# Kernel optimization log

Hardware: AMD Instinct MI355X
Metric: run time of the kernel (lower is better)

## Reference

```python
"""Hybrid diffusion / flow-matching backbone: DEPTH layers of a parallel-branch trunk, run for
(i) a context pass over x_prompt and (ii) one denoising step over x_sample, sharing all weights.

Per layer (sandwich RMSNorm + adaLN modulation on both sub-layers):
  h   = RMSNorm_pre(x) * (1 + scale1) + shift1            (c for latents, learned c_ctx for context)
  one combined input projection h @ w_in -> [q | k | v | fourier | u,v | gate_a | gate_f | gate_c]
  A: 2-D neighbourhood attention (8 heads x 128): latent query -> min(8,ROWS) x 16 clamped grid
     window of latent keys + ALL context keys in one softmax, learned per-head 2-D relative bias
     on the window; context query -> all context keys (no position)
  B: Fourier mixing (4 channel groups x 128): Re(2-D DFT over (positions, group channels))
  C: chunked spatial gating (4 groups x 128): u * (W_s RMSNorm(v) + b) in chunks of 128 positions
  merge: sum_i sigmoid(gate_i) * (branch_i @ w_br_i)  (D_MODEL wide), then @ w_out
  x  += gate1 * RMSNorm_post(mixer)
  x  += gate2 * RMSNorm_post(squared-ReLU MLP(RMSNorm_pre(x) * (1 + scale2) + shift2))

Inputs:
  x_prompt (BATCH, SEQ, D_MODEL)               context tokens of new requests
  x_sample (DEC_BATCH, DEC_SEQ, D_MODEL)       noisy latent tokens (grid DEC_SEQ//GRID_W x GRID_W)
  cache_k, cache_v (DEC_BATCH, DEPTH, PAST_LEN, N_HEADS_A, HEAD_DIM)  cached context keys / values
  c (DEC_BATCH, D_MODEL), c_ctx (D_MODEL,)     conditioning vectors
  weights stacked with leading DEPTH dim
Output tuple:
  y_prompt    (BATCH, SEQ, D_MODEL)
  y_sample    (DEC_BATCH, DEC_SEQ, D_MODEL)
  new_cache_k (BATCH, DEPTH, SEQ, N_HEADS_A, HEAD_DIM)
  new_cache_v (BATCH, DEPTH, SEQ, N_HEADS_A, HEAD_DIM)
"""
import math, functools
import jax, jax.numpy as jnp
from jax import lax

D_MODEL = 2048
BATCH = 32
SEQ = 256
DEPTH = 4
DEC_BATCH = 2
DEC_SEQ = 1024
PAST_LEN = 512

GRID_W = 64
HEAD_DIM = 128
N_HEADS_A = 8
W_A = N_HEADS_A * HEAD_DIM
GROUP_DIM = 128
N_GROUPS_F = 4
W_F = N_GROUPS_F * GROUP_DIM
N_GROUPS_C = 4
W_C = N_GROUPS_C * GROUP_DIM
CHUNK = 128
MAX_WIN_R = 8
WIN_C = 16
QBLK = 128
D_FF = 4 * D_MODEL
N_MOD = 6
IN_WIDTH = 3 * W_A + W_F + 2 * W_C + 3 * D_MODEL
RMS_EPS = 1e-6


def _rmsnorm(x, g):
    x32 = x.astype(jnp.float32)
    y = x32 * lax.rsqrt(jnp.mean(x32 * x32, axis=-1, keepdims=True) + RMS_EPS)
    return (y * g.astype(jnp.float32)).astype(x.dtype)


def _context_attention(q, k, v):
    B, S, H, hd = q.shape
    scale = 1.0 / math.sqrt(hd)
    qb = q.reshape(B, S // QBLK, QBLK, H, hd).transpose(1, 0, 2, 3, 4)

    def one_block(qi):
        s = jnp.einsum('bqhd,bkhd->bhqk', qi, k).astype(jnp.float32) * scale
        p = jax.nn.softmax(s, axis=-1).astype(v.dtype)
        return jnp.einsum('bhqk,bkhd->bqhd', p, v)

    o = lax.map(one_block, qb)
    return o.transpose(1, 0, 2, 3, 4).reshape(B, S, H * hd)


def _neighbourhood_attention(q, k, v, ck, cv, rpb):
    B, N, H, hd = q.shape
    rows = N // GRID_W
    win_r = min(MAX_WIN_R, rows)
    scale = 1.0 / math.sqrt(hd)
    r = jnp.arange(rows)
    r_start = jnp.clip(r - win_r // 2, 0, rows - win_r)
    row_idx = r_start[:, None] + jnp.arange(win_r)[None, :]
    qc = jnp.arange(GRID_W)
    c_start = jnp.clip(qc - WIN_C // 2, 0, GRID_W - WIN_C)
    kc = jnp.arange(GRID_W)
    col_valid = (kc[None, :] >= c_start[:, None]) & (kc[None, :] < c_start[:, None] + WIN_C)
    dr = row_idx - r[:, None] + (MAX_WIN_R - 1)
    dc = jnp.clip(kc[None, :] - qc[:, None], -(WIN_C - 1), WIN_C - 1) + (WIN_C - 1)
    bias = rpb[:, dr[:, None, :, None], dc[None, :, None, :]]
    bias = bias.transpose(1, 2, 0, 3, 4).astype(jnp.float32)

    qg = q.reshape(B, rows, GRID_W, H, hd)
    kg = k.reshape(B, rows, GRID_W, H, hd)
    vg = v.reshape(B, rows, GRID_W, H, hd)
    k_rows = kg[:, row_idx]
    v_rows = vg[:, row_idx]

    s_lat = jnp.einsum('brqhd,brikhd->brqhik', qg, k_rows).astype(jnp.float32) * scale + bias[None]
    s_lat = jnp.where(col_valid[None, None, :, None, None, :], s_lat, -jnp.inf)
    s_ctx = jnp.einsum('brqhd,blhd->brqhl', qg, ck).astype(jnp.float32) * scale
    n_lat = win_r * GRID_W
    s = jnp.concatenate([s_lat.reshape(B, rows, GRID_W, H, n_lat), s_ctx], axis=-1)
    p = jax.nn.softmax(s, axis=-1).astype(v.dtype)
    p_lat = p[..., :n_lat].reshape(B, rows, GRID_W, H, win_r, GRID_W)
    p_ctx = p[..., n_lat:]
    o = (jnp.einsum('brqhik,brikhd->brqhd', p_lat, v_rows)
         + jnp.einsum('brqhl,blhd->brqhd', p_ctx, cv))
    return o.reshape(B, N, H * hd)


def _fourier_mix(f):
    B, N, _ = f.shape
    fg = f.reshape(B, N, N_GROUPS_F, GROUP_DIM).astype(jnp.float32)
    y = jnp.fft.fft2(fg, axes=(1, 3), norm='ortho').real
    return y.astype(f.dtype).reshape(B, N, W_F)


def _spatial_gating(uv, g_sgu, w_sp, b_sp):
    B, N, _ = uv.shape
    uv = jax.nn.gelu(uv, approximate=False)
    u, v = jnp.split(uv, 2, axis=-1)
    v = _rmsnorm(v.reshape(B, N, N_GROUPS_C, GROUP_DIM), g_sgu)
    vc = v.reshape(B, N // CHUNK, CHUNK, N_GROUPS_C, GROUP_DIM)
    s = jnp.einsum('gpq,bcqgd->bcpgd', w_sp, vc) + b_sp.T[:, :, None]
    return u * s.reshape(B, N, W_C)


def _layer(x, mod, attend, w_in, w_br_a, w_br_f, w_br_c, w_out, g_sgu, w_sp, b_sp,
           g_pre_mix, g_post_mix, g_pre_mlp, g_post_mlp, w1, w2):
    sh1, sc1, gt1, sh2, sc2, gt2 = jnp.split(mod, N_MOD, axis=-1)
    B, N, _ = x.shape
    h = _rmsnorm(x, g_pre_mix) * (1.0 + sc1) + sh1
    proj = h @ w_in
    splits = (W_A, 2 * W_A, 3 * W_A, 3 * W_A + W_F, 3 * W_A + W_F + 2 * W_C,
              3 * W_A + W_F + 2 * W_C + D_MODEL, 3 * W_A + W_F + 2 * W_C + 2 * D_MODEL)
    q, k, v, f, uv, ga, gf, gc = jnp.split(proj, splits, axis=-1)
    q = q.reshape(B, N, N_HEADS_A, HEAD_DIM)
    k = k.reshape(B, N, N_HEADS_A, HEAD_DIM)
    v = v.reshape(B, N, N_HEADS_A, HEAD_DIM)
    o_a = attend(q, k, v)
    o_f = _fourier_mix(f)
    o_c = _spatial_gating(uv, g_sgu, w_sp, b_sp)
    merged = (jax.nn.sigmoid(ga) * (o_a @ w_br_a)
              + jax.nn.sigmoid(gf) * (o_f @ w_br_f)
              + jax.nn.sigmoid(gc) * (o_c @ w_br_c))
    x = x + gt1 * _rmsnorm(merged @ w_out, g_post_mix)
    h = _rmsnorm(x, g_pre_mlp) * (1.0 + sc2) + sh2
    ff = jnp.square(jax.nn.relu(h @ w1)) @ w2
    x = x + gt2 * _rmsnorm(ff, g_post_mlp)
    return x, k, v


def setup_inputs(seed: int = 0) -> dict:
    key = jax.random.key(seed)
    ks = jax.random.split(key, 32)

    def nrm(k, shape, scale):
        return jax.random.normal(k, shape, jnp.float32) * scale

    def gain(k, shape):
        return 1.0 + 0.02 * jax.random.normal(k, shape, jnp.float32)

    return {
        "x_prompt": nrm(ks[0], (BATCH, SEQ, D_MODEL), 1.0),
        "x_sample": nrm(ks[1], (DEC_BATCH, DEC_SEQ, D_MODEL), 1.0),
        "cache_k": nrm(ks[2], (DEC_BATCH, DEPTH, PAST_LEN, N_HEADS_A, HEAD_DIM), 1.0),
        "cache_v": nrm(ks[3], (DEC_BATCH, DEPTH, PAST_LEN, N_HEADS_A, HEAD_DIM), 1.0),
        "c": nrm(ks[4], (DEC_BATCH, D_MODEL), 1.0),
        "c_ctx": nrm(ks[5], (D_MODEL,), 1.0),
        "w_ada": nrm(ks[6], (DEPTH, D_MODEL, N_MOD * D_MODEL), 0.5 * D_MODEL ** -0.5),
        "b_ada": nrm(ks[7], (DEPTH, N_MOD * D_MODEL), 0.02),
        "g_pre_mix": gain(ks[8], (DEPTH, D_MODEL)),
        "g_post_mix": gain(ks[9], (DEPTH, D_MODEL)),
        "g_pre_mlp": gain(ks[10], (DEPTH, D_MODEL)),
        "g_post_mlp": gain(ks[11], (DEPTH, D_MODEL)),
        "w_in": nrm(ks[12], (DEPTH, D_MODEL, IN_WIDTH), D_MODEL ** -0.5),
        "rpb": nrm(ks[13], (DEPTH, N_HEADS_A, 2 * MAX_WIN_R - 1, 2 * WIN_C - 1), 0.5),
        "g_sgu": gain(ks[14], (DEPTH, N_GROUPS_C, GROUP_DIM)),
        "w_spatial": nrm(ks[15], (DEPTH, N_GROUPS_C, CHUNK, CHUNK), CHUNK ** -0.5),
        "b_spatial": gain(ks[16], (DEPTH, N_GROUPS_C, CHUNK)),
        "w_br_a": nrm(ks[17], (DEPTH, W_A, D_MODEL), W_A ** -0.5),
        "w_br_f": nrm(ks[18], (DEPTH, W_F, D_MODEL), W_F ** -0.5),
        "w_br_c": nrm(ks[19], (DEPTH, W_C, D_MODEL), W_C ** -0.5),
        "w_out": nrm(ks[20], (DEPTH, D_MODEL, D_MODEL), D_MODEL ** -0.5),
        "w_mlp1": nrm(ks[21], (DEPTH, D_MODEL, D_FF), D_MODEL ** -0.5),
        "w_mlp2": nrm(ks[22], (DEPTH, D_FF, D_MODEL), D_FF ** -0.5),
    }


def reference(x_prompt, x_sample, cache_k, cache_v, c, c_ctx, w_ada, b_ada,
              g_pre_mix, g_post_mix, g_pre_mlp, g_post_mlp, w_in, rpb, g_sgu,
              w_spatial, b_spatial, w_br_a, w_br_f, w_br_c, w_out, w_mlp1, w_mlp2):
    y_p = x_prompt
    y_s = x_sample
    silu_ctx = jax.nn.silu(c_ctx)
    silu_c = jax.nn.silu(c)
    new_k, new_v = [], []
    for l in range(DEPTH):
        shared = (w_in[l], w_br_a[l], w_br_f[l], w_br_c[l], w_out[l], g_sgu[l],
                  w_spatial[l], b_spatial[l], g_pre_mix[l], g_post_mix[l],
                  g_pre_mlp[l], g_post_mlp[l], w_mlp1[l], w_mlp2[l])
        mod_ctx = silu_ctx @ w_ada[l] + b_ada[l]
        mod_lat = (silu_c @ w_ada[l] + b_ada[l])[:, None, :]
        y_p, k_l, v_l = _layer(y_p, mod_ctx, _context_attention, *shared)
        new_k.append(k_l)
        new_v.append(v_l)
        attend_lat = functools.partial(_neighbourhood_attention, ck=cache_k[:, l],
                                       cv=cache_v[:, l], rpb=rpb[l])
        y_s, _, _ = _layer(y_s, mod_lat, attend_lat, *shared)
    new_cache_k = jnp.stack(new_k, axis=1)
    new_cache_v = jnp.stack(new_v, axis=1)
    return (y_p, y_s, new_cache_k, new_cache_v)
```

## Files before the change

### kernel.hip

```cpp
#include <hip/hip_runtime.h>
#include <cstdio>
#include <cstdint>

#ifndef MK_PER_PHASE
#define MK_PER_PHASE 0
#endif

#define LAS __attribute__((address_space(3)))
#define GAS __attribute__((address_space(1)))
typedef unsigned short bf16_t;
typedef short bf16x8 __attribute__((ext_vector_type(8)));
typedef short s16x4 __attribute__((ext_vector_type(4)));
typedef float f32x2 __attribute__((ext_vector_type(2)));
typedef float f32x4 __attribute__((ext_vector_type(4)));
typedef float f32x16 __attribute__((ext_vector_type(16)));
typedef unsigned u32x2 __attribute__((ext_vector_type(2)));
typedef unsigned u32x4 __attribute__((ext_vector_type(4)));

constexpr int D = 2048, M_CTX = 8192, M_LAT = 2048, M = M_CTX + M_LAT, DEPTH = 4;
constexpr int IN_W = 10752, D_FF = 8192, P2W = 7680;
constexpr int P2_F = 0, P2_U = 512, P2_V = 1024, P2_GA = 1536, P2_GF = 3584, P2_GC = 5632;
constexpr int OB_A = 0, OB_F = 1024, OB_C = 1536;
constexpr float RMS_EPS = 1e-6f;
constexpr size_t OUT_YS = (size_t)M_CTX * D, OUT_CK = (size_t)M * D, OUT_CV = OUT_CK + (size_t)32 * 4 * 256 * 1024;

constexpr size_t MiB = 1u << 20;
constexpr size_t WS_CTL = 0, CTL_BYTES = MiB;
constexpr size_t SZ_WIN = (size_t)IN_W * D * 2, SZ_WSQ = (size_t)D * D * 2, SZ_W1 = (size_t)D_FF * D * 2;
constexpr size_t WS_WIN = CTL_BYTES;
constexpr size_t WS_WBR = WS_WIN + 4 * SZ_WIN;
constexpr size_t WS_WOUT = WS_WBR + 4 * SZ_WSQ;
constexpr size_t WS_W1 = WS_WOUT + 4 * SZ_WSQ;
constexpr size_t WS_W2 = WS_W1 + 4 * SZ_W1;
constexpr size_t WS_TW256 = WS_W2 + 4 * SZ_W1;
constexpr size_t WS_TW1024 = WS_TW256 + 256 * 512 * 2;
constexpr size_t WS_WF = WS_TW1024 + 1024 * 2048 * 2;
constexpr size_t WS_WSP = WS_WF + 1024 * 512 * 2;
constexpr size_t WS_CK = WS_WSP + 4 * 4 * 128 * 128 * 2;
constexpr size_t WS_CV = WS_CK + (size_t)2 * 4 * 512 * 1024 * 2;
constexpr size_t WS_MOD = WS_CV + (size_t)2 * 4 * 512 * 1024 * 2;
constexpr size_t WS_H = ((WS_MOD + 4 * 3 * 12288 * 4) + 4095) & ~(size_t)4095;
constexpr size_t WS_QKV = WS_H + (size_t)M * D * 2;
constexpr size_t WS_P2 = WS_QKV + (size_t)3 * M * 1024 * 2;
constexpr size_t WS_FF1 = WS_QKV;
constexpr size_t WS_TT = WS_P2 + (size_t)M * P2W * 2;
constexpr size_t WS_TTL = WS_TT + (size_t)32 * 4 * 128 * 512 * 2;
constexpr size_t WS_OBR = WS_TT + (size_t)M * 1024 * 2;
constexpr size_t WS_MRG = WS_OBR + (size_t)M * D * 2;
constexpr size_t WS_MIX = WS_MRG + (size_t)M * D * 2;
constexpr size_t WS_END = WS_MIX + (size_t)M * D * 4;
static_assert((size_t)M * D_FF * 2 <= (size_t)3 * M * 1024 * 2 + (size_t)M * P2W * 2, "FF1 overlay fits");
constexpr int CW_BAR = 4096;

constexpr int RING_BYTES = 131072, MISC_OFF = RING_BYTES + 320, LDS_BYTES = 147456;

#define LDS_WAIT() asm volatile("s_waitcnt lgkmcnt(0)" ::: "memory")
#define VM_WAIT() asm volatile("s_waitcnt vmcnt(0)" ::: "memory")

__device__ __forceinline__ unsigned cvt_pk_bf16(float lo, float hi) { unsigned r; asm volatile("v_cvt_pk_bf16_f32 %0, %1, %2" : "=v"(r) : "v"(lo), "v"(hi)); return r; }
__device__ __forceinline__ float bf2f(unsigned short h) { return __uint_as_float((unsigned)h << 16); }
__device__ __forceinline__ float bflo(unsigned w) { return __uint_as_float(w << 16); }
__device__ __forceinline__ float bfhi(unsigned w) { return __uint_as_float(w & 0xffff0000u); }
__device__ __forceinline__ float shx(float v, int o, int lane) { return __int_as_float(__builtin_amdgcn_ds_bpermute((lane ^ o) << 2, __float_as_int(v))); }
__device__ __forceinline__ float wave_sum(float v, int lane) {
#pragma unroll
    for (int o = 1; o < 64; o <<= 1) v += shx(v, o, lane);
    return v;
}

namespace pg8 {
constexpr int BM = 256, BK = 64, HALF = 128, HTB = HALF * BK * 2, STAGE_BYTES = 8 * HTB, NXCD = 8, WGM = 8;
__host__ __device__ __forceinline__ int lds_byte(int r, int c) { const int st = (r >> 4) * 2 + (c >> 5), rr = r & 15, cc = c & 31, ob = rr * 64 + cc * 2; return st * 1024 + (ob ^ (((ob >> 9) & 1) << 5)); }
__host__ __device__ __forceinline__ void stage_rc(int b, int& R, int& C) { const int st = b / 1024, sb = b % 1024, swz = sb ^ (((sb >> 9) & 1) << 5); R = (st >> 1) * 16 + swz / 64; C = (st & 1) * 32 + (swz % 64) / 2; }
__host__ __device__ __forceinline__ int perm32(int rho) { const int n = rho >> 4, i = rho & 15; return 8 * (i >> 2) + 4 * n + (i & 3); }

struct Unit { int pm, pn; const char* a; const char* b; };
struct Dims { int lda, ldb, K; };

struct TileOrder {
    const char* A; const char* Bt; size_t tA, tB; int nM, nN, nwg, G, c;
    __device__ __forceinline__ void init(const void* A_, size_t lda, const void* Bt_, size_t ldb, int M_, int N_, int G_, int c_) {
        A = (const char*)A_; Bt = (const char*)Bt_; tA = (size_t)BM * lda * 2; tB = (size_t)BM * ldb * 2; nM = M_ / BM; nN = N_ / BM; nwg = nM * nN; G = G_; c = c_; }
    __device__ __forceinline__ bool next(int i, Unit& u) const {
        const long L = (long)i * G + c; if (c < 0 || L >= nwg) return false;
        int wgid = (int)L; { const int q = nwg / NXCD, r = nwg % NXCD, xcd = wgid % NXCD, off = wgid / NXCD; wgid = (xcd < r ? xcd * (q + 1) : r * (q + 1) + (xcd - r) * q) + off; }
        const int nig = WGM * nN, gid = wgid / nig, fm = gid * WGM, gsz = (nM - fm) < WGM ? (nM - fm) : WGM;
        u.pm = fm + ((wgid % nig) % gsz); u.pn = (wgid % nig) / gsz; u.a = A + (size_t)u.pm * tA; u.b = Bt + (size_t)u.pn * tB; return true;
    }
};
struct BatchOrder {
    const char* A; const char* Bt; size_t tA, tB, bB; int nM, nN, nB, G, c, rt0;
    __device__ __forceinline__ bool next(int i, Unit& u) const {
        const long L = (long)i * G + c; if (c < 0 || L >= (long)nB * nM * nN) return false;
        const int b = (int)L / (nM * nN), r = (int)L % (nM * nN), pm = r / nN, pn = r % nN;
        u.a = A + (size_t)pm * tA; u.b = Bt + (size_t)b * bB + (size_t)pn * tB; u.pm = rt0 + b * nM + pm; u.pn = pn; return true;
    }
};

__device__ __forceinline__ f32x2 gelu_pk(f32x2 v) {
    const f32x2 av = __builtin_elementwise_abs(v), d = av * 0.2316418882f + 1.0f;
    f32x2 t; t.x = __builtin_amdgcn_rcpf(d.x); t.y = __builtin_amdgcn_rcpf(d.y);
    f32x2 q = t * 0.5307027145f + (-0.7265760135f); q = q * t + 0.7107068705f; q = q * t + (-0.142248368f); q = q * t + 0.127414796f; q = q * t;
    const f32x2 s = (v * v) * (-0.72134752044f);
    f32x2 e; e.x = __builtin_amdgcn_exp2f(s.x); e.y = __builtin_amdgcn_exp2f(s.y);
    const f32x2 m = v * (q * e), r = v - m;
    f32x2 o; o.x = v.x < 0.f ? m.x : r.x; o.y = v.y < 0.f ? m.y : r.y; return o;
}
__device__ __forceinline__ float sigmoidf_(float x) { return __builtin_amdgcn_rcpf(1.0f + __builtin_amdgcn_exp2f(-1.4426950408889634f * x)); }

typedef f32x4 Acc[2][2][4][2];
__device__ __forceinline__ u32x4 pack8(f32x4 v0, f32x4 v1) { u32x4 w; w.x = cvt_pk_bf16(v0[0], v0[1]); w.y = cvt_pk_bf16(v0[2], v0[3]); w.z = cvt_pk_bf16(v1[0], v1[1]); w.w = cvt_pk_bf16(v1[2], v1[3]); return w; }

struct EpiProj {
    static constexpr bool PERM = true;
    bf16_t* QKV; bf16_t* P2; float* ck; float* cv;
    __device__ __forceinline__ void operator()(const Acc& acc, const Unit& u, int wr, int wc, int fr, int fq) const {
        const int row0 = u.pm * BM + wr * 64 + fr, colw = wc * 32 + 8 * fq, pn = u.pn;
        if (pn < 12) {
            const int t = pn >> 2, cb = (pn & 3) * 256 + colw;
            bf16_t* base = QKV + (size_t)t * M * 1024 + cb;
            float* cbase = (t == 1 ? ck : cv) + cb;
            const bool wc_ = (t >= 1) && (u.pm < 32);
#pragma unroll
            for (int ai = 0; ai < 2; ++ai)
#pragma unroll
                for (int m = 0; m < 4; ++m) { const int row = row0 + ai * HALF + m * 16;
#pragma unroll
                    for (int bj = 0; bj < 2; ++bj) { const f32x4 v0 = acc[ai][bj][m][0], v1 = acc[ai][bj][m][1];
                        *(u32x4*)(base + (size_t)row * 1024 + bj * HALF) = pack8(v0, v1);
                        if (wc_) { float* cp = cbase + ((size_t)(row >> 8) * 1024 + (row & 255)) * 1024 + bj * HALF; *(f32x4*)cp = v0; *(f32x4*)(cp + 4) = v1; } } }
        } else {
            const int act = pn < 14 ? 0 : (pn < 18 ? 1 : 2);
            bf16_t* base = P2 + (pn - 12) * 256 + colw;
#pragma unroll
            for (int ai = 0; ai < 2; ++ai)
#pragma unroll
                for (int m = 0; m < 4; ++m) { const int row = row0 + ai * HALF + m * 16;
#pragma unroll
                    for (int bj = 0; bj < 2; ++bj) { f32x4 v0 = acc[ai][bj][m][0], v1 = acc[ai][bj][m][1];
                        if (act == 1) { f32x2 a = gelu_pk((f32x2){v0[0], v0[1]}), b = gelu_pk((f32x2){v0[2], v0[3]}), c = gelu_pk((f32x2){v1[0], v1[1]}), d = gelu_pk((f32x2){v1[2], v1[3]});
                            v0 = (f32x4){a.x, a.y, b.x, b.y}; v1 = (f32x4){c.x, c.y, d.x, d.y}; }
                        else if (act == 2) {
#pragma unroll
                            for (int e = 0; e < 4; ++e) { v0[e] = sigmoidf_(v0[e]); v1[e] = sigmoidf_(v1[e]); } }
                        *(u32x4*)(base + (size_t)row * P2W + bj * HALF) = pack8(v0, v1); } }
        }
    }
};
struct EpiTT {
    static constexpr bool PERM = true;
    bf16_t* TTC; bf16_t* TTL;
    __device__ __forceinline__ void operator()(const Acc& acc, const Unit& u, int wr, int wc, int fr, int fq) const {
        const int g = u.pm, tok0 = u.pn * BM + wc * 32 + 8 * fq;
#pragma unroll
        for (int bj = 0; bj < 2; ++bj) { const int tok = tok0 + bj * HALF;
            bf16_t* colp; int rs, js;
            if (tok < M_CTX) { const int b = tok >> 8, n1 = tok & 255; colp = TTC + ((size_t)(b * 4 + g) * 128) * 512 + n1; rs = 512; js = 256; }
            else { const int tl = tok - M_CTX, b = tl >> 10, n1 = tl & 1023; colp = TTL + ((size_t)(b * 4 + g) * 128) * 2048 + n1; rs = 2048; js = 1024; }
#pragma unroll
            for (int ai = 0; ai < 2; ++ai)
#pragma unroll
                for (int m = 0; m < 4; ++m) { const int k2 = wr * 64 + m * 16 + fr;
                    *(u32x4*)(colp + (size_t)k2 * rs + ai * js) = pack8(acc[ai][bj][m][0], acc[ai][bj][m][1]); } }
    }
};
struct EpiFour2 {
    static constexpr bool PERM = true;
    bf16_t* OBR; float scale;
    __device__ __forceinline__ void operator()(const Acc& acc, const Unit& u, int wr, int wc, int fr, int fq) const {
        const int row0 = u.pm * BM + wr * 64 + fr, col0 = OB_F + u.pn * BM + wc * 32 + 8 * fq;
#pragma unroll
        for (int ai = 0; ai < 2; ++ai)
#pragma unroll
            for (int m = 0; m < 4; ++m) { bf16_t* rowp = OBR + (size_t)(row0 + ai * HALF + m * 16) * D + col0;
#pragma unroll
                for (int bj = 0; bj < 2; ++bj) *(u32x4*)(rowp + bj * HALF) = pack8(acc[ai][bj][m][0] * scale, acc[ai][bj][m][1] * scale); }
    }
};
template <int SEG> struct EpiBranch {
    static constexpr bool PERM = true;
    const bf16_t* gate; float* T; bf16_t* MRG;
    __device__ __forceinline__ void operator()(const Acc& acc, const Unit& u, int wr, int wc, int fr, int fq) const {
        const int row0 = u.pm * BM + wr * 64 + fr, col0 = u.pn * BM + wc * 32 + 8 * fq;
#pragma unroll
        for (int ai = 0; ai < 2; ++ai)
#pragma unroll
            for (int m = 0; m < 4; ++m) { const size_t row = (size_t)(row0 + ai * HALF + m * 16);
#pragma unroll
                for (int bj = 0; bj < 2; ++bj) { const int col = col0 + bj * HALF;
                    const u32x4 gw = *(const u32x4*)(gate + row * P2W + col);
                    f32x4 v0 = acc[ai][bj][m][0], v1 = acc[ai][bj][m][1];
                    v0 = v0 * (f32x4){bflo(gw.x), bfhi(gw.x), bflo(gw.y), bfhi(gw.y)}; v1 = v1 * (f32x4){bflo(gw.z), bfhi(gw.z), bflo(gw.w), bfhi(gw.w)};
                    float* tp = T + row * D + col;
                    if (SEG > 0) { v0 = v0 + *(const f32x4*)tp; v1 = v1 + *(const f32x4*)(tp + 4); }
                    if (SEG < 2) { *(f32x4*)tp = v0; *(f32x4*)(tp + 4) = v1; }
                    else *(u32x4*)(MRG + row * D + col) = pack8(v0, v1); } }
    }
};
struct EpiF32 {
    static constexpr bool PERM = false;
    float* O; int ldc;
    __device__ __forceinline__ void operator()(const Acc& acc, const Unit& u, int wr, int wc, int fr, int fq) const {
        const int row0 = u.pm * BM + wr * 64 + fr, col0 = u.pn * BM + wc * 32 + 4 * fq;
#pragma unroll
        for (int ai = 0; ai < 2; ++ai)
#pragma unroll
            for (int m = 0; m < 4; ++m) { float* rowp = O + (size_t)(row0 + ai * HALF + m * 16) * ldc + col0;
#pragma unroll
                for (int bj = 0; bj < 2; ++bj)
#pragma unroll
                    for (int n = 0; n < 2; ++n) *(f32x4*)(rowp + bj * HALF + n * 16) = acc[ai][bj][m][n]; }
    }
};
struct EpiRelu2 {
    static constexpr bool PERM = true;
    bf16_t* O; int ldc;
    __device__ __forceinline__ void operator()(const Acc& acc, const Unit& u, int wr, int wc, int fr, int fq) const {
        const int row0 = u.pm * BM + wr * 64 + fr, col0 = u.pn * BM + wc * 32 + 8 * fq;
#pragma unroll
        for (int ai = 0; ai < 2; ++ai)
#pragma unroll
            for (int m = 0; m < 4; ++m) { bf16_t* rowp = O + (size_t)(row0 + ai * HALF + m * 16) * ldc + col0;
#pragma unroll
                for (int bj = 0; bj < 2; ++bj) { f32x4 v0 = acc[ai][bj][m][0], v1 = acc[ai][bj][m][1];
#pragma unroll
                    for (int e = 0; e < 4; ++e) { const float a = fmaxf(v0[e], 0.f), b = fmaxf(v1[e], 0.f); v0[e] = a * a; v1[e] = b * b; }
                    *(u32x4*)(rowp + bj * HALF) = pack8(v0, v1); } }
    }
};

template <class Epi, class Sched, bool ALIGN_EPI>
__device__ __forceinline__ void gemm_phase(LAS unsigned char* lds, const Dims g, const Sched& S, const Epi& E) {
    int tid_ = threadIdx.x; asm volatile("" : "+v"(tid_));
    const int tid = tid_, wid = __builtin_amdgcn_readfirstlane(tid >> 6), lane = tid & 63, wr = wid >> 2, wc = wid & 3, fr = lane & 15, fq = lane >> 4;
    const int nt = g.K / BK;
    unsigned voffA[2], voffB[2];
#pragma unroll
    for (int i = 0; i < 2; ++i) { int R, C; stage_rc(tid * 16 + i * 8192, R, C); const int Rb = Epi::PERM ? ((R & ~31) + perm32(R & 31)) : R;
        voffA[i] = (unsigned)(R * g.lda + C) * 2u; voffB[i] = (unsigned)(Rb * g.ldb + C) * 2u; }
    const size_t kstep = (size_t)(BK * 2);
    const size_t hA = (size_t)HALF * g.lda * 2, hB = (size_t)HALF * g.ldb * 2;
    const unsigned ldsw = (unsigned)wid * 1024u;
    const int aoff = lds_byte(wr * 64 + fr, fq * 8), boff = lds_byte(wc * 32 + fr, fq * 8);
#define PG8_SA(b, h) (((b) * 2 + (h)) * HTB)
#define PG8_SB(b, h) ((4 + (b) * 2 + (h)) * HTB)
#define PG8_STAGE(bufoff, gbase, voff) do { _Pragma("unroll") for (int _i = 0; _i < 2; ++_i) \
        __builtin_amdgcn_global_load_lds((const unsigned*)((const char*)(gbase) + (voff)[_i]), (LAS unsigned*)(lds + (bufoff) + ldsw + _i * 8192), 16, 0, 0); } while (0)
#define PG8_LDA(dst, b, h) do { _Pragma("unroll") for (int m = 0; m < 4; ++m) _Pragma("unroll") for (int k = 0; k < 2; ++k) dst[m][k] = *(const LAS bf16x8*)(lds + PG8_SA(b, h) + aoff + m * 2048 + k * 1024); } while (0)
#define PG8_LDB(dst, b, h) do { _Pragma("unroll") for (int n = 0; n < 2; ++n) _Pragma("unroll") for (int k = 0; k < 2; ++k) dst[n][k] = *(const LAS bf16x8*)(lds + PG8_SB(b, h) + boff + n * 2048 + k * 1024); } while (0)
#define PG8_MMA(ai, bj, At, Bt) do { __builtin_amdgcn_s_setprio(1); _Pragma("unroll") for (int m = 0; m < 4; ++m) _Pragma("unroll") for (int n = 0; n < 2; ++n) _Pragma("unroll") for (int k = 0; k < 2; ++k) \
        acc[ai][bj][m][n] = __builtin_amdgcn_mfma_f32_16x16x32_bf16(Bt[n][k], At[m][k], acc[ai][bj][m][n], 0, 0, 0); __builtin_amdgcn_s_setprio(0); } while (0)
#define PG8_WAIT_V(n) asm volatile("s_waitcnt vmcnt(" #n ")" ::: "memory")
#define PG8_WAIT_L(n) asm volatile("s_waitcnt lgkmcnt(" #n ")" ::: "memory")
#define PG8_BAR __builtin_amdgcn_s_barrier()
#define PG8_SCHED __builtin_amdgcn_sched_barrier(0)
    Unit cur, nxt; int ui = 0;
    if (!S.next(0, cur)) return;
    Acc acc;
#pragma unroll
    for (int a = 0; a < 2; ++a)
#pragma unroll
        for (int b = 0; b < 2; ++b)
#pragma unroll
            for (int m = 0; m < 4; ++m)
#pragma unroll
                for (int n = 0; n < 2; ++n) acc[a][b][m][n] = (f32x4){0.f, 0.f, 0.f, 0.f};
    bf16x8 At[4][2], B0[2][2], B1[2][2];
    const char* cA = cur.a; const char* cB = cur.b;
    PG8_STAGE(PG8_SB(0, 0), cB, voffB); PG8_STAGE(PG8_SB(0, 1), cB + hB, voffB); PG8_STAGE(PG8_SA(0, 0), cA, voffA); PG8_STAGE(PG8_SA(0, 1), cA + hA, voffA);
    if (wr == 1) PG8_BAR;
    PG8_WAIT_V(2); PG8_BAR;
    PG8_STAGE(PG8_SB(1, 0), cB + kstep, voffB); PG8_STAGE(PG8_SA(1, 0), cA + kstep, voffA); PG8_STAGE(PG8_SB(1, 1), cB + hB + kstep, voffB);
    PG8_WAIT_V(6); PG8_BAR;
    for (;;) {
        const bool has_next = S.next(ui + 1, nxt);
        const char* nA = has_next ? nxt.a : cA; const char* nB = has_next ? nxt.b : cB;
        for (int t = 0; t < nt; t += 2) {
            const bool last = (t == nt - 2);
            const char* a1 = cA + (size_t)(t + 1) * kstep;
            const char* a2 = last ? nA : cA + (size_t)(t + 2) * kstep; const char* b2 = last ? nB : cB + (size_t)(t + 2) * kstep;
            const char* a3 = a2 + kstep; const char* b3 = b2 + kstep;
            PG8_LDB(B0, 0, 0); PG8_LDB(B1, 0, 1); PG8_SCHED; PG8_LDA(At, 0, 0); PG8_STAGE(PG8_SA(1, 1), a1 + hA, voffA);
            PG8_WAIT_V(8); PG8_WAIT_L(0); PG8_BAR; PG8_MMA(0, 0, At, B0); PG8_MMA(0, 1, At, B1); PG8_BAR; PG8_SCHED;
            PG8_LDA(At, 0, 1); PG8_STAGE(PG8_SB(0, 0), b2, voffB); PG8_STAGE(PG8_SB(0, 1), b2 + hB, voffB); PG8_STAGE(PG8_SA(0, 0), a2, voffA);
            PG8_WAIT_V(8); PG8_WAIT_L(0); PG8_BAR; PG8_MMA(1, 0, At, B0); PG8_MMA(1, 1, At, B1); PG8_BAR; PG8_SCHED;
            PG8_LDB(B0, 1, 0); PG8_LDB(B1, 1, 1); PG8_SCHED; PG8_LDA(At, 1, 0); PG8_STAGE(PG8_SA(0, 1), a2 + hA, voffA);
            PG8_WAIT_V(8); PG8_WAIT_L(0); PG8_BAR; PG8_MMA(0, 0, At, B0); PG8_MMA(0, 1, At, B1); PG8_BAR; PG8_SCHED;
            PG8_LDA(At, 1, 1); PG8_STAGE(PG8_SB(1, 0), b3, voffB); PG8_STAGE(PG8_SB(1, 1), b3 + hB, voffB); PG8_STAGE(PG8_SA(1, 0), a3, voffA);
            PG8_WAIT_V(8); PG8_WAIT_L(0); PG8_BAR; PG8_MMA(1, 0, At, B0); PG8_MMA(1, 1, At, B1); PG8_BAR; PG8_SCHED;
        }
        if constexpr (ALIGN_EPI) { if (wr == 0) PG8_BAR; }
        E(acc, cur, wr, wc, fr, fq);
        if (!has_next) break;
#pragma unroll
        for (int a = 0; a < 2; ++a)
#pragma unroll
            for (int b = 0; b < 2; ++b)
#pragma unroll
                for (int m = 0; m < 4; ++m)
#pragma unroll
                    for (int n = 0; n < 2; ++n) acc[a][b][m][n] = (f32x4){0.f, 0.f, 0.f, 0.f};
        cur = nxt; cA = nA; cB = nB; ++ui;
        if constexpr (ALIGN_EPI) { if (wr == 1) PG8_BAR; }
    }
    PG8_WAIT_V(0);
    if constexpr (!ALIGN_EPI) { if (wr == 0) PG8_BAR; }
    PG8_BAR;
#undef PG8_SA
#undef PG8_SB
#undef PG8_STAGE
#undef PG8_LDA
#undef PG8_LDB
#undef PG8_MMA
#undef PG8_WAIT_V
#undef PG8_WAIT_L
#undef PG8_BAR
#undef PG8_SCHED
}
}

namespace att {
constexpr int NW = 8, QBLK = 32, KVBLK = 64, LD = 1024, LDO = D;
constexpr float SCALE = 0.088388347648318440f, THR = 8.f;
constexpr int SHM_V = KVBLK * 128 * 2, SHM_K = KVBLK * 128 * 2, OFF_WS = 2 * SHM_V + 2 * SHM_K, OFF_RPB = OFF_WS + NW * 64 * 4, ATT_LDS = OFF_RPB + 2048;
#define KSWZ(row, colB) ((row) * 256 + ((colB) ^ (((row) & 7) << 4)))
#define SBAR() __builtin_amdgcn_sched_barrier(0)
__device__ __forceinline__ int crow(int r, int hi) { return (r & 3) + 8 * (r >> 2) + 4 * hi; }
__device__ __forceinline__ bf16x8 ld8(const bf16_t* p) { return *reinterpret_cast<const bf16x8*>(p); }

__device__ __forceinline__ void partialSM(f32x16& p0, f32x16& p1, float& m_reg, float& mn, float& alpha) {
  constexpr float C = SCALE * 1.4426950408889634f;
  float pmax = p0[0];
#pragma unroll
  for (int r = 1; r < 16; ++r) pmax = fmaxf(pmax, p0[r]);
#pragma unroll
  for (int r = 0; r < 16; ++r) pmax = fmaxf(pmax, p1[r]);
  { auto rr = __builtin_amdgcn_permlane32_swap(__float_as_uint(pmax), __float_as_uint(pmax), false, false);
    pmax = fmaxf(__uint_as_float(rr[0]), __uint_as_float(rr[1])); }
  if (__builtin_expect(__all(pmax - m_reg <= THR / SCALE), 1)) { mn = m_reg; alpha = 1.f; }
  else { mn = fmaxf(m_reg, pmax); alpha = __builtin_amdgcn_exp2f((m_reg - mn) * C); m_reg = mn; }
  float mnC = -mn * C;
#pragma unroll
  for (int r = 0; r < 16; ++r) p0[r] = fmaf(p0[r], C, mnC);
#pragma unroll
  for (int r = 0; r < 16; ++r) p1[r] = fmaf(p1[r], C, mnC);
#pragma unroll
  for (int r = 0; r < 16; ++r) p0[r] = __builtin_amdgcn_exp2f(p0[r]);
}
__device__ __forceinline__ void finishSM(f32x16& p0, f32x16& p1, float alpha, float& l_reg, bf16x8& pa0, bf16x8& pa1, bf16x8& pa2, bf16x8& pa3) {
#pragma unroll
  for (int r = 0; r < 16; ++r) p1[r] = __builtin_amdgcn_exp2f(p1[r]);
  float ps = 0;
#pragma unroll
  for (int r = 0; r < 16; ++r) ps += p0[r];
#pragma unroll
  for (int r = 0; r < 16; ++r) ps += p1[r];
  { auto rr = __builtin_amdgcn_permlane32_swap(__float_as_uint(ps), __float_as_uint(ps), false, false);
    ps = __uint_as_float(rr[0]) + __uint_as_float(rr[1]); }
  l_reg = l_reg * alpha + ps;
#define PK4(P, BASE, OUT) do { unsigned a0 = cvt_pk_bf16(P[BASE + 0], P[BASE + 1]), a1 = cvt_pk_bf16(P[BASE + 2], P[BASE + 3]);   \
    unsigned b0 = cvt_pk_bf16(P[BASE + 4], P[BASE + 5]), b1 = cvt_pk_bf16(P[BASE + 6], P[BASE + 7]);                              \
    auto r0 = __builtin_amdgcn_permlane32_swap(a0, b0, false, false); auto r1 = __builtin_amdgcn_permlane32_swap(a1, b1, false, false); \
    u32x4 w = {r0[0], r1[0], r0[1], r1[1]}; OUT = *reinterpret_cast<bf16x8*>(&w); } while (0)
  PK4(p0, 0, pa0); PK4(p0, 8, pa1); PK4(p1, 0, pa2); PK4(p1, 8, pa3);
#undef PK4
}
__device__ __forceinline__ void qkt(f32x16& p0, f32x16& p1, const char* Ks, const bf16x8* qr, int r32, int hi) {
  p0 = f32x16{}; p1 = f32x16{};
#pragma unroll
  for (int d0 = 0; d0 < 8; ++d0) { int cb = (d0 * 16 + hi * 8) * 2;
    bf16x8 b0 = *reinterpret_cast<const bf16x8*>(Ks + KSWZ(r32, cb));
    bf16x8 b1 = *reinterpret_cast<const bf16x8*>(Ks + KSWZ(32 + r32, cb));
    p0 = __builtin_amdgcn_mfma_f32_32x32x16_bf16(b0, qr[d0], p0, 0, 0, 0);
    p1 = __builtin_amdgcn_mfma_f32_32x32x16_bf16(b1, qr[d0], p1, 0, 0, 0); }
}
__device__ __forceinline__ int v_st(int k, int c) { const int kk = (k & ~0xC) | ((k & 4) << 1) | ((k & 8) >> 1); return ((kk >> 3) * 4 + (c >> 5)) * 512 + ((kk & 7) * 32 + (c & 31)) * 2; }
__device__ __forceinline__ int v_rd_base(int lane) { return ((lane & 3) << 3) | (((lane >> 2) & 3) << 6) | (((lane >> 4) & 1) << 5) | (((lane >> 5) & 1) << 8); }
constexpr int v_rd_off(int d0, int ks, int half) { return d0 * 512 + ks * 4096 + half * 2048; }
template <int OFF> __device__ __forceinline__ s16x4 tr_read(int vb) {
  s16x4 r; asm volatile("ds_read_b64_tr_b16 %0, %1 offset:%2" : "=&v"(r) : "v"(vb), "i"(OFF) : "memory"); return r;
}
template <int D0> __device__ __forceinline__ void pv_one(f32x16& od, int vb, bf16x8 pa0, bf16x8 pa1, bf16x8 pa2, bf16x8 pa3) {
  const s16x4 l0 = tr_read<v_rd_off(D0, 0, 0)>(vb), h0 = tr_read<v_rd_off(D0, 0, 1)>(vb), l1 = tr_read<v_rd_off(D0, 1, 0)>(vb), h1 = tr_read<v_rd_off(D0, 1, 1)>(vb);
  const s16x4 l2 = tr_read<v_rd_off(D0, 2, 0)>(vb), h2 = tr_read<v_rd_off(D0, 2, 1)>(vb), l3 = tr_read<v_rd_off(D0, 3, 0)>(vb), h3 = tr_read<v_rd_off(D0, 3, 1)>(vb);
  asm volatile("s_waitcnt lgkmcnt(0)" ::: "memory"); SBAR();
#define PK(L, H) (bf16x8){L[0], L[1], L[2], L[3], H[0], H[1], H[2], H[3]}
  od = __builtin_amdgcn_mfma_f32_32x32x16_bf16(pa0, PK(l0, h0), od, 0, 0, 0);
  od = __builtin_amdgcn_mfma_f32_32x32x16_bf16(pa1, PK(l1, h1), od, 0, 0, 0);
  od = __builtin_amdgcn_mfma_f32_32x32x16_bf16(pa2, PK(l2, h2), od, 0, 0, 0);
  od = __builtin_amdgcn_mfma_f32_32x32x16_bf16(pa3, PK(l3, h3), od, 0, 0, 0);
#undef PK
}
__device__ __forceinline__ void pv_d0(f32x16* o, int vb, bf16x8 pa0, bf16x8 pa1, bf16x8 pa2, bf16x8 pa3) {
  pv_one<0>(o[0], vb, pa0, pa1, pa2, pa3); pv_one<1>(o[1], vb, pa0, pa1, pa2, pa3); pv_one<2>(o[2], vb, pa0, pa1, pa2, pa3); pv_one<3>(o[3], vb, pa0, pa1, pa2, pa3);
}
__device__ __forceinline__ void apply_bias(f32x16& p0, f32x16& p1, int kr, int qr, int rs, int qc, int cs, const float* rpbs, int hi) {
  const bool row_ok = (unsigned)(kr - rs) < 8u;
  const int base = (kr - qr + 7) * 31 + 15 - qc;
  const float ninf = -__builtin_inff();
#pragma unroll
  for (int r = 0; r < 16; ++r) {
    const int kc0 = crow(r, hi), kc1 = 32 + kc0;
    const bool ok0 = row_ok && ((unsigned)(kc0 - cs) < 16u), ok1 = row_ok && ((unsigned)(kc1 - cs) < 16u);
    const float b0 = rpbs[ok0 ? base + kc0 : 0], b1 = rpbs[ok1 ? base + kc1 : 0];
    p0[r] = ok0 ? p0[r] + b0 : ninf; p1[r] = ok1 ? p1[r] + b1 : ninf;
  }
}
template <bool LAT>
__device__ __forceinline__ void body(const bf16_t* __restrict__ Qb, const bf16_t* __restrict__ K0, const bf16_t* __restrict__ V0, int nt0,
                                     const bf16_t* __restrict__ K1, const bf16_t* __restrict__ V1, int NT, bf16_t* __restrict__ Ob, char* lds, int kr0, int qrb) {
  int tid_ = threadIdx.x; asm volatile("" : "+v"(tid_));
  const int tid = tid_, wid = tid >> 6, lane = tid & 63, r32 = lane & 31, hi = lane >> 5;
  char* V_lds = lds; char* K_lds = lds + 2 * SHM_V;
  float* ws = (float*)(lds + OFF_WS) + wid * 64; float* li_l = ws; float* al_l = ws + 32;
  const float* rpbs = (const float*)(lds + OFF_RPB);
  const int qr = qrb + (wid >> 1), qc = (wid & 1) * 32 + r32;
  const int rs = min(max(qr - 4, 0), 8), cs = min(max(qc - 8, 0), 48);
  float m_reg = -1e30f, l_reg = 0; f32x16 o[4] = {}; bf16x8 qreg[8];
  const bf16_t* Qw = Qb + (long)(wid * QBLK + r32) * LD + hi * 8;
#pragma unroll
  for (int d0 = 0; d0 < 8; ++d0) qreg[d0] = ld8(Qw + d0 * 16);
  const int sr = tid >> 4, sc = (tid & 15) * 8, vst0 = v_st(sr, sc), vst1 = v_st(32 + sr, sc);
  const int vb0 = (int)(uintptr_t)V_lds + v_rd_base(lane);
  struct { bf16x8 vs0, vs1, ks0, ks1; } sr_[2];
#define SLOAD(i, t) do { const int t_ = (t); const bf16_t* kp_ = (t_ < nt0) ? K0 + (long)t_ * KVBLK * LD : K1 + (long)(t_ - nt0) * KVBLK * LD; \
    const bf16_t* vp_ = (t_ < nt0) ? V0 + (long)t_ * KVBLK * LD : V1 + (long)(t_ - nt0) * KVBLK * LD; \
    sr_[i].vs0 = ld8(vp_ + (long)sr * LD + sc); sr_[i].vs1 = ld8(vp_ + (long)(32 + sr) * LD + sc); \
    sr_[i].ks0 = ld8(kp_ + (long)sr * LD + sc); sr_[i].ks1 = ld8(kp_ + (long)(32 + sr) * LD + sc); } while (0)
#define SWRITE(b, i) do { *(bf16x8*)(V_lds + (b) * SHM_V + vst0) = sr_[i].vs0;          \
    *(bf16x8*)(V_lds + (b) * SHM_V + vst1) = sr_[i].vs1; int kc = sc * 2;               \
    *(bf16x8*)(K_lds + (b) * SHM_K + KSWZ(sr, kc)) = sr_[i].ks0;                       \
    *(bf16x8*)(K_lds + (b) * SHM_K + KSWZ(32 + sr, kc)) = sr_[i].ks1; } while (0)
#define SWAIT() asm volatile("s_waitcnt vmcnt(4)" ::: "memory")
#define RESC(a) do { if (__any((a) < 1.f)) { if (hi == 0) al_l[r32] = (a); asm volatile("s_waitcnt lgkmcnt(0)" ::: "memory"); \
    _Pragma("unroll") for (int d = 0; d < 4; ++d) _Pragma("unroll") for (int r = 0; r < 16; ++r) o[d][r] *= al_l[crow(r, hi)]; } } while (0)
#define BIAS(P0, P1, t) do { if (LAT) { const int t_ = (t); if (t_ < nt0) apply_bias(P0, P1, kr0 + t_, qr, rs, qc, cs, rpbs, hi); } } while (0)
  f32x16 pA0, pA1, pB0, pB1; float mnA, mnB, alA, alB; bf16x8 pa0, pa1, pa2, pa3;
  constexpr int SE = 0, SO = 1;
  SLOAD(SE, 0); asm volatile("s_waitcnt vmcnt(0)" ::: "memory"); SWRITE(0, SE); __syncthreads();
  qkt(pA0, pA1, K_lds, qreg, r32, hi); BIAS(pA0, pA1, 0); partialSM(pA0, pA1, m_reg, mnA, alA);
  SLOAD(SO, 1); if (2 < NT) SLOAD(SE, 2);
  SWAIT(); SWRITE(1, SO); __syncthreads();
  for (int j = 1; j + 1 < NT; j += 2) {
    SBAR(); qkt(pB0, pB1, K_lds + SHM_K, qreg, r32, hi);
    finishSM(pA0, pA1, alA, l_reg, pa0, pa1, pa2, pa3); SBAR();
    SLOAD(SO, j + 2); SBAR();
    pv_d0(o, vb0, pa0, pa1, pa2, pa3); BIAS(pB0, pB1, j); partialSM(pB0, pB1, m_reg, mnB, alB);
    __syncthreads(); SWAIT(); SWRITE(0, SE);
    RESC(alB); __syncthreads();
    SBAR(); qkt(pA0, pA1, K_lds, qreg, r32, hi);
    finishSM(pB0, pB1, alB, l_reg, pa0, pa1, pa2, pa3); SBAR();
    if (j + 3 < NT) SLOAD(SE, j + 3); SBAR();
    pv_d0(o, vb0 + SHM_V, pa0, pa1, pa2, pa3); BIAS(pA0, pA1, j + 1); partialSM(pA0, pA1, m_reg, mnA, alA);
    __syncthreads(); SWAIT(); SWRITE(1, SO);
    RESC(alA); __syncthreads();
  }
  SBAR(); qkt(pB0, pB1, K_lds + SHM_K, qreg, r32, hi);
  finishSM(pA0, pA1, alA, l_reg, pa0, pa1, pa2, pa3); SBAR();
  pv_d0(o, vb0, pa0, pa1, pa2, pa3); BIAS(pB0, pB1, NT - 1); partialSM(pB0, pB1, m_reg, mnB, alB);
  __syncthreads(); RESC(alB);
  finishSM(pB0, pB1, alB, l_reg, pa0, pa1, pa2, pa3); SBAR();
  pv_d0(o, vb0 + SHM_V, pa0, pa1, pa2, pa3);
  if (hi == 0) li_l[r32] = l_reg; asm volatile("s_waitcnt lgkmcnt(0)" ::: "memory");
  float rli[16];
#pragma unroll
  for (int r = 0; r < 16; ++r) rli[r] = __builtin_amdgcn_rcpf(li_l[crow(r, hi)]);
  bf16_t* Ow = Ob + (long)(wid * QBLK) * LDO;
#pragma unroll
  for (int r = 0; r < 16; ++r) { const int orow = crow(r, hi);
#pragma unroll
    for (int d0 = 0; d0 < 4; ++d0) Ow[(long)orow * LDO + d0 * 32 + r32] = (bf16_t)(cvt_pk_bf16(o[d0][r] * rli[r], 0.f) & 0xffffu); }
#undef SLOAD
#undef SWRITE
#undef SWAIT
#undef RESC
#undef BIAS
}
}

#define XB_TMO      128
#define XB_XCNT(j)  (256  + 64 * (j))
#define XB_XSUB(j)  (1280 + 64 * (j))
#define XB_XGEN(j)  (2304 + 64 * (j))
#define XB_TOP      3328
#define XB_TOPGEN   3392
#define XCD_BAR_WORDS 3456
#define XB_SPIN_CAP (1u << 18)
__device__ __forceinline__ unsigned xb_ld(unsigned* p)              { return __hip_atomic_load(p, __ATOMIC_RELAXED, __HIP_MEMORY_SCOPE_AGENT); }
__device__ __forceinline__ unsigned xb_add(unsigned* p, unsigned v) { return __hip_atomic_fetch_add(p, v, __ATOMIC_RELAXED, __HIP_MEMORY_SCOPE_AGENT); }
__device__ __forceinline__ unsigned xb_xcc_id() { return (unsigned)__builtin_amdgcn_s_getreg((3 << 11) | 20) & 0xFu; }
#define XB_SPIN(cond, bar) do { unsigned _sp = 0; while (cond) { __builtin_amdgcn_s_sleep(1); \
    if ((++_sp & 255u) == 0u) { if (xb_ld(&(bar)[XB_TMO])) break; if (_sp > XB_SPIN_CAP) { atomicAdd(&(bar)[XB_TMO], 1u); break; } } } } while (0)
struct XcdBarrier { unsigned* bar; unsigned x; volatile LAS unsigned* st; };
__device__ __forceinline__ XcdBarrier xcd_barrier_post(unsigned* bar, volatile LAS unsigned* st) {
    XcdBarrier b; b.bar = bar; b.x = xb_xcc_id(); b.st = st;
    if (threadIdx.x == 0) (void)xb_add(&bar[XB_XCNT(b.x)], 1u);
    return b;
}
__device__ __forceinline__ void xcd_barrier_complete(unsigned* bar, unsigned x, unsigned& nloc, unsigned& nx) {
    const unsigned G = gridDim.x * gridDim.y * gridDim.z;
    unsigned sum, cnt, mine, sp = 0u;
    for (;;) {
        sum = 0u; cnt = 0u; mine = 0u;
#pragma unroll
        for (unsigned j = 0; j < 16; ++j) { const unsigned c = xb_ld(&bar[XB_XCNT(j)]); sum += c; cnt += (c > 0u) ? 1u : 0u; mine = (j == x) ? c : mine; }
        if (sum == G) break;
        __builtin_amdgcn_s_sleep(1);
        if ((++sp & 255u) == 0u) { if (xb_ld(&bar[XB_TMO])) break; if (sp > XB_SPIN_CAP) { atomicAdd(&bar[XB_TMO], 1u); break; } }
    }
    nloc = mine > 0u ? mine : 1u; nx = cnt > 0u ? cnt : 1u;
}
__device__ __forceinline__ void xcd_barrier(const XcdBarrier& b) {
    asm volatile("s_waitcnt vmcnt(0)" ::: "memory");
    __syncthreads();
    if (threadIdx.x == 0) {
        unsigned* bar = b.bar;
        __builtin_amdgcn_s_waitcnt(0);
        unsigned nloc = b.st[0], nx = b.st[1];
        if (nloc == 0u) { xcd_barrier_complete(bar, b.x, nloc, nx); b.st[0] = nloc; b.st[1] = nx; }
        const unsigned old = xb_add(&bar[XB_XSUB(b.x)], 1u);
        const unsigned gen = old / nloc;
        if (old + 1u == (gen + 1u) * nloc) {
            __builtin_amdgcn_fence(__ATOMIC_RELEASE, "agent");
            asm volatile("s_waitcnt vmcnt(0)" ::: "memory");
            const unsigned og = xb_add(&bar[XB_TOP], 1u);
            const unsigned tg = og / nx;
            if (og + 1u == (tg + 1u) * nx) xb_add(&bar[XB_TOPGEN], 1u);
            else XB_SPIN(xb_ld(&bar[XB_TOPGEN]) == tg, bar);
            __builtin_amdgcn_fence(__ATOMIC_ACQUIRE, "agent");
            xb_add(&bar[XB_XGEN(b.x)], 1u);
            asm volatile("s_waitcnt vmcnt(0)" ::: "memory");
        } else {
            XB_SPIN(xb_ld(&bar[XB_XGEN(b.x)]) == gen, bar);
            __builtin_amdgcn_fence(__ATOMIC_ACQUIRE, "agent");
            asm volatile("s_waitcnt vmcnt(0)" ::: "memory");
        }
    }
    __syncthreads();
}

struct Args { const float* in[23]; float* out; unsigned char* ws; int ph_lo, ph_hi; };
enum { I_XP = 0, I_XS, I_CK, I_CV, I_C, I_CCTX, I_WADA, I_BADA, I_GPREMIX, I_GPOSTMIX, I_GPREMLP, I_GPOSTMLP, I_WIN, I_RPB, I_GSGU, I_WSP, I_BSP, I_WBRA, I_WBRF, I_WBRC, I_WOUT, I_W1, I_W2 };
constexpr int NPRE = 2, NLP = 9, NPH = NPRE + DEPTH * NLP;

struct Frame {
    LAS unsigned char* lds; char* ldsg;
    int tid, lane, wave, G, bx;
};
typedef const __attribute__((address_space(4))) Args* KArgs;
__device__ __forceinline__ KArgs kargs() { KArgs p = (KArgs)__builtin_amdgcn_kernarg_segment_ptr(); asm volatile("" : "+s"(p)); return p; }
__device__ __forceinline__ int fresh_tid() { int t = threadIdx.x; asm volatile("" : "+v"(t)); return t; }
__device__ __forceinline__ void refresh(Frame& F) { F.tid = fresh_tid(); F.lane = F.tid & 63; F.wave = __builtin_amdgcn_readfirstlane(F.tid >> 6); int g = gridDim.x, b = blockIdx.x; asm volatile("" : "+s"(g), "+s"(b)); F.G = g; F.bx = b; }

__device__ __forceinline__ void tr_item(const float* W, int N, bf16_t* WT, int ldt, int koff, LAS float* scr, int item, int lane) {
    const int nblk = N / 32, kb = item / nblk, nb = item % nblk, k0 = 64 * kb, n0 = 32 * nb;
#pragma unroll 8
    for (int i = 0; i < 32; ++i) { const int kk = 2 * i + (lane >> 5); scr[kk * 33 + (lane & 31)] = W[(size_t)(k0 + kk) * N + n0 + (lane & 31)]; }
    LDS_WAIT(); asm volatile("" ::: "memory");
    const int c = lane & 7;
#pragma unroll
    for (int j = 0; j < 4; ++j) { const int n = (lane >> 3) + 8 * j; const LAS float* s = scr + (8 * c) * 33 + n;
        u32x4 o; o.x = cvt_pk_bf16(s[0 * 33], s[1 * 33]); o.y = cvt_pk_bf16(s[2 * 33], s[3 * 33]); o.z = cvt_pk_bf16(s[4 * 33], s[5 * 33]); o.w = cvt_pk_bf16(s[6 * 33], s[7 * 33]);
        *(u32x4*)(WT + (size_t)(n0 + n) * ldt + koff + k0 + 8 * c) = o; }
    LDS_WAIT(); asm volatile("" ::: "memory");
}
__device__ __forceinline__ bf16_t f2bf(float v) { return (bf16_t)(cvt_pk_bf16(v, 0.f) & 0xffffu); }

__device__ __forceinline__ void p0_weights(Frame& F) {
    refresh(F); KArgs A = kargs(); unsigned char* ws = A->ws;
    LAS float* scr = (LAS float*)(F.lds + F.wave * 16384);
    const int gw = F.bx * 8 + F.wave, NGW = F.G * 8;
    constexpr int I_IN = 32 * 336, I_BA = 16 * 64, I_BF = 8 * 64, I_BC = 8 * 64, I_OUT = 32 * 64, I_1 = 32 * 256, I_2 = 128 * 64, NPL = I_IN + I_BA + I_BF + I_BC + I_OUT + I_1 + I_2;
    for (int it = gw; it < DEPTH * NPL; it += NGW) {
        const int l = it / NPL; int r = it % NPL;
        const float* W; int N; bf16_t* WT; int ldt = D, koff = 0;
        if (r < I_IN) { W = A->in[I_WIN] + (size_t)l * D * IN_W; N = IN_W; WT = (bf16_t*)(ws + WS_WIN + l * SZ_WIN); }
        else if ((r -= I_IN) < I_BA) { W = A->in[I_WBRA] + (size_t)l * 1024 * D; N = D; WT = (bf16_t*)(ws + WS_WBR + l * SZ_WSQ); }
        else if ((r -= I_BA) < I_BF) { W = A->in[I_WBRF] + (size_t)l * 512 * D; N = D; WT = (bf16_t*)(ws + WS_WBR + l * SZ_WSQ); koff = 1024; }
        else if ((r -= I_BF) < I_BC) { W = A->in[I_WBRC] + (size_t)l * 512 * D; N = D; WT = (bf16_t*)(ws + WS_WBR + l * SZ_WSQ); koff = 1536; }
        else if ((r -= I_BC) < I_OUT) { W = A->in[I_WOUT] + (size_t)l * D * D; N = D; WT = (bf16_t*)(ws + WS_WOUT + l * SZ_WSQ); }
        else if ((r -= I_OUT) < I_1) { W = A->in[I_W1] + (size_t)l * D * D_FF; N = D_FF; WT = (bf16_t*)(ws + WS_W1 + l * SZ_W1); }
        else { r -= I_1; W = A->in[I_W2] + (size_t)l * D_FF * D; N = D; WT = (bf16_t*)(ws + WS_W2 + l * SZ_W1); ldt = D_FF; }
        tr_item(W, N, WT, ldt, koff, scr, r, F.lane);
    }
}
__device__ __forceinline__ void p0_tables(Frame& F) {
    refresh(F); KArgs A = kargs(); unsigned char* ws = A->ws;
    const int gt = F.bx * 512 + F.tid, GT = F.G * 512;
    bf16_t* tw256 = (bf16_t*)(ws + WS_TW256); bf16_t* tw1024 = (bf16_t*)(ws + WS_TW1024); bf16_t* wf = (bf16_t*)(ws + WS_WF);
    for (int i = gt; i < 256 * 512; i += GT) { const int k1 = i >> 9, cc = i & 511, n = cc & 255, ph = (k1 * n) & 255; const float a = (float)ph * (1.0f / 256.0f);
        tw256[i] = f2bf(cc < 256 ? __builtin_amdgcn_cosf(a) : -__builtin_amdgcn_sinf(a)); }
    for (int i = gt; i < 1024 * 2048; i += GT) { const int k1 = i >> 11, cc = i & 2047, n = cc & 1023, ph = (k1 * n) & 1023; const float a = (float)ph * (1.0f / 1024.0f);
        tw1024[i] = f2bf(cc < 1024 ? __builtin_amdgcn_cosf(a) : -__builtin_amdgcn_sinf(a)); }
    for (int i = gt; i < 1024 * 512; i += GT) { const int m = i >> 9, cc = i & 511, g = m >> 8, j = (m >> 7) & 1, k2 = m & 127, g2 = cc >> 7, n2 = cc & 127, ph = (k2 * n2) & 127; const float a = (float)ph * (1.0f / 128.0f);
        wf[i] = f2bf((g == g2) ? (j ? __builtin_amdgcn_sinf(a) : __builtin_amdgcn_cosf(a)) : 0.f); }
    { const f32x4* s = (const f32x4*)A->in[I_WSP]; u32x4* d = (u32x4*)(ws + WS_WSP);
      for (int i = gt; i < 4 * 4 * 128 * 128 / 8; i += GT) d[i] = pg8::pack8(s[2 * i], s[2 * i + 1]); }
    { const f32x4* s = (const f32x4*)A->in[I_CK]; u32x4* d = (u32x4*)(ws + WS_CK);
      for (int i = gt; i < 2 * 4 * 512 * 1024 / 8; i += GT) d[i] = pg8::pack8(s[2 * i], s[2 * i + 1]); }
    { const f32x4* s = (const f32x4*)A->in[I_CV]; u32x4* d = (u32x4*)(ws + WS_CV);
      for (int i = gt; i < 2 * 4 * 512 * 1024 / 8; i += GT) d[i] = pg8::pack8(s[2 * i], s[2 * i + 1]); }
}
__device__ __forceinline__ void p0_mod(Frame& F) {
    refresh(F); KArgs A = kargs();
    __syncthreads();
    LAS float* sv = (LAS float*)F.lds;
    LAS float* red = (LAS float*)(F.lds + 32768);
    { const float* cc = A->in[I_CCTX]; const float* c = A->in[I_C];
      for (int i = F.tid; i < 3 * D; i += 512) { const int v = i >> 11, k = i & 2047; const float x = v == 0 ? cc[k] : c[(v - 1) * D + k]; sv[i] = x * __builtin_amdgcn_rcpf(1.0f + __expf(-x)); } }
    __syncthreads();
    float* MOD = (float*)(A->ws + WS_MOD); const float* wada = A->in[I_WADA]; const float* bada = A->in[I_BADA];
    for (int item = F.bx; item < DEPTH * 192; item += F.G) {
        const int l = item / 192, j0 = (item % 192) * 64;
        const float* W = wada + (size_t)l * D * 12288 + j0 + (F.lane & 15) * 4;
        const int kbase = F.wave * 256 + (F.lane >> 4);
        f32x4 a0 = {0.f, 0.f, 0.f, 0.f}, a1 = a0, a2 = a0;
#pragma unroll 8
        for (int i = 0; i < 64; ++i) { const int k = kbase + 4 * i; const f32x4 w = *(const f32x4*)(W + (size_t)k * 12288);
            a0 += w * sv[k]; a1 += w * sv[D + k]; a2 += w * sv[2 * D + k]; }
#pragma unroll
        for (int e = 0; e < 4; ++e) { a0[e] += shx(a0[e], 16, F.lane); a0[e] += shx(a0[e], 32, F.lane); a1[e] += shx(a1[e], 16, F.lane); a1[e] += shx(a1[e], 32, F.lane); a2[e] += shx(a2[e], 16, F.lane); a2[e] += shx(a2[e], 32, F.lane); }
        if (F.lane < 16) { *(LAS f32x4*)(red + (F.wave * 3 + 0) * 64 + F.lane * 4) = a0; *(LAS f32x4*)(red + (F.wave * 3 + 1) * 64 + F.lane * 4) = a1; *(LAS f32x4*)(red + (F.wave * 3 + 2) * 64 + F.lane * 4) = a2; }
        __syncthreads();
        if (F.tid < 192) { const int v = F.tid >> 6, jj = F.tid & 63; float s = bada[l * 12288 + j0 + jj];
#pragma unroll
            for (int w = 0; w < 8; ++w) s += red[(w * 3 + v) * 64 + jj];
            MOD[(size_t)(l * 3 + v) * 12288 + j0 + jj] = s; }
        __syncthreads();
    }
}

__device__ __forceinline__ int mod_index(int m) { return m < M_CTX ? 0 : 1 + ((m - M_CTX) >> 10); }
__device__ __forceinline__ void norm_mod_store(const f32x4 (&v)[8], float rstd, const float* g, const float* sc, const float* sh, bf16_t* hrow, int lane) {
#pragma unroll
    for (int j = 0; j < 8; ++j) { const int c4 = lane + 64 * j; const f32x4 gg = ((const f32x4*)g)[c4], s1 = ((const f32x4*)sc)[c4], s0 = ((const f32x4*)sh)[c4];
        const f32x4 h = v[j] * rstd * gg * (1.0f + s1) + s0;
        u32x2 w; w.x = cvt_pk_bf16(h[0], h[1]); w.y = cvt_pk_bf16(h[2], h[3]); ((u32x2*)hrow)[c4] = w; }
}
__device__ __forceinline__ float sumsq8(const f32x4 (&v)[8], int lane) {
    float s = 0.f;
#pragma unroll
    for (int j = 0; j < 8; ++j) s += (v[j][0] * v[j][0] + v[j][1] * v[j][1]) + (v[j][2] * v[j][2] + v[j][3] * v[j][3]);
    return wave_sum(s, lane);
}
__device__ __forceinline__ void p1_norm0(Frame& F) {
    refresh(F); KArgs A = kargs();
    const int gw = F.bx * 8 + F.wave, NGW = F.G * 8;
    const float* MOD = (const float*)(A->ws + WS_MOD); bf16_t* H = (bf16_t*)(A->ws + WS_H);
    const float* xp = A->in[I_XP]; const float* xs = A->in[I_XS]; const float* gpm = A->in[I_GPREMIX]; float* out = A->out;
    for (int m = gw; m < M; m += NGW) {
        const float* src = m < M_CTX ? xp + (size_t)m * D : xs + (size_t)(m - M_CTX) * D;
        f32x4 v[8];
#pragma unroll
        for (int j = 0; j < 8; ++j) v[j] = ((const f32x4*)src)[F.lane + 64 * j];
        const float rstd = __builtin_amdgcn_rsqf(sumsq8(v, F.lane) * (1.0f / D) + RMS_EPS);
        float* xo = out + (size_t)m * D;
#pragma unroll
        for (int j = 0; j < 8; ++j) ((f32x4*)xo)[F.lane + 64 * j] = v[j];
        const float* mv = MOD + (size_t)mod_index(m) * 12288;
        norm_mod_store(v, rstd, gpm, mv + 1 * D, mv + 0 * D, H + (size_t)m * D, F.lane);
    }
}
__device__ __forceinline__ void thin_phase(Frame& F, int i_gpost, int l, int gate_off, int i_gnext, int ln, int sc_off, int sh_off) {
    refresh(F); KArgs A = kargs();
    const int gw = F.bx * 8 + F.wave, NGW = F.G * 8;
    bf16_t* H = (bf16_t*)(A->ws + WS_H); const float* Y = (const float*)(A->ws + WS_MIX); float* out = A->out;
    const float* g_post = A->in[i_gpost] + l * D; const float* modc = (const float*)(A->ws + WS_MOD) + (size_t)l * 3 * 12288;
    const float* g_next = i_gnext >= 0 ? A->in[i_gnext] + ln * D : nullptr; const float* modn = (const float*)(A->ws + WS_MOD) + (size_t)ln * 3 * 12288;
    for (int m = gw; m < M; m += NGW) {
        const int mi = mod_index(m);
        const float* yr = Y + (size_t)m * D; float* xr = out + (size_t)m * D;
        f32x4 y[8], x[8];
#pragma unroll
        for (int j = 0; j < 8; ++j) { y[j] = ((const f32x4*)yr)[F.lane + 64 * j]; x[j] = ((const f32x4*)xr)[F.lane + 64 * j]; }
        const float r1 = __builtin_amdgcn_rsqf(sumsq8(y, F.lane) * (1.0f / D) + RMS_EPS);
        const float* gt = modc + (size_t)mi * 12288 + gate_off;
#pragma unroll
        for (int j = 0; j < 8; ++j) { const int c4 = F.lane + 64 * j; x[j] = x[j] + ((const f32x4*)gt)[c4] * (y[j] * r1 * ((const f32x4*)g_post)[c4]); ((f32x4*)xr)[c4] = x[j]; }
        if (g_next) {
            const float r2 = __builtin_amdgcn_rsqf(sumsq8(x, F.lane) * (1.0f / D) + RMS_EPS);
            const float* mv = modn + (size_t)mi * 12288;
            norm_mod_store(x, r2, g_next, mv + sc_off, mv + sh_off, H + (size_t)m * D, F.lane);
        }
    }
}

__device__ __forceinline__ void sg_unit(Frame& F, KArgs A, int l, int unit) {
    const int c = unit >> 2, g = unit & 3, row0 = c * 128;
    const bf16_t* P2 = (const bf16_t*)(A->ws + WS_P2); bf16_t* OBR = (bf16_t*)(A->ws + WS_OBR);
    LAS bf16_t* vT = (LAS bf16_t*)F.lds;
    {
        const int pos = F.tid >> 2, d0 = (F.tid & 3) * 32;
        const bf16_t* vp = P2 + (size_t)(row0 + pos) * P2W + P2_V + g * 128 + d0;
        u32x4 w[4];
#pragma unroll
        for (int i = 0; i < 4; ++i) w[i] = ((const u32x4*)vp)[i];
        float v[32];
#pragma unroll
        for (int i = 0; i < 4; ++i)
#pragma unroll
            for (int e = 0; e < 4; ++e) { v[i * 8 + e * 2] = bflo(w[i][e]); v[i * 8 + e * 2 + 1] = bfhi(w[i][e]); }
        float ss = 0.f;
#pragma unroll
        for (int i = 0; i < 32; ++i) ss += v[i] * v[i];
        ss += shx(ss, 1, F.lane); ss += shx(ss, 2, F.lane);
        const float rstd = __builtin_amdgcn_rsqf(ss * (1.0f / 128.0f) + RMS_EPS);
        const float* gs = A->in[I_GSGU] + (l * 4 + g) * 128 + d0;
#pragma unroll
        for (int i = 0; i < 32; ++i) vT[(d0 + i) * 136 + pos] = f2bf(v[i] * rstd * gs[i]);
    }
    __syncthreads();
    {
        const int fr = F.lane & 15, quad = F.lane >> 4, pcol = F.wave * 16 + fr;
        const bf16_t* wp = (const bf16_t*)(A->ws + WS_WSP) + ((size_t)(l * 4 + g) * 128 + pcol) * 128 + quad * 8;
        bf16x8 bfr[4];
#pragma unroll
        for (int kk = 0; kk < 4; ++kk) bfr[kk] = *(const bf16x8*)(wp + kk * 32);
        f32x4 acc[8];
#pragma unroll
        for (int dt = 0; dt < 8; ++dt) { acc[dt] = (f32x4){0.f, 0.f, 0.f, 0.f};
#pragma unroll
            for (int kk = 0; kk < 4; ++kk) { const bf16x8 afr = *(const LAS bf16x8*)(vT + (dt * 16 + fr) * 136 + kk * 32 + quad * 8);
                acc[dt] = __builtin_amdgcn_mfma_f32_16x16x32_bf16(afr, bfr[kk], acc[dt], 0, 0, 0); } }
        const float bias = A->in[I_BSP][(l * 4 + g) * 128 + pcol];
        const bf16_t* up = P2 + (size_t)(row0 + pcol) * P2W + P2_U + g * 128 + quad * 4;
        bf16_t* op = OBR + (size_t)(row0 + pcol) * D + OB_C + g * 128 + quad * 4;
#pragma unroll
        for (int dt = 0; dt < 8; ++dt) { const u32x2 uw = *(const u32x2*)(up + dt * 16);
            u32x2 o; o.x = cvt_pk_bf16(bflo(uw.x) * (acc[dt][0] + bias), bfhi(uw.x) * (acc[dt][1] + bias)); o.y = cvt_pk_bf16(bflo(uw.y) * (acc[dt][2] + bias), bfhi(uw.y) * (acc[dt][3] + bias));
            *(u32x2*)(op + dt * 16) = o; }
    }
    __syncthreads();
}

__global__ void __launch_bounds__(512, 2) fwd(Args args) {
    extern __shared__ __attribute__((aligned(16))) unsigned char lds[];
    Frame F;
    F.lds = (LAS unsigned char*)lds; F.ldsg = (char*)lds;
    refresh(F);
    volatile LAS unsigned* MISC = (volatile LAS unsigned*)(F.lds + MISC_OFF);
    for (int u = F.tid; u < (LDS_BYTES - RING_BYTES) / 4; u += 512) ((LAS unsigned*)(F.lds + RING_BYTES))[u] = 0u;
    __syncthreads();
    const int lo = args.ph_lo, hi = args.ph_hi;
    XcdBarrier bar; bar.bar = (unsigned*)(args.ws + WS_CTL) + CW_BAR; bar.x = 0; bar.st = nullptr;
    if (hi - lo > 1) bar = xcd_barrier_post((unsigned*)(args.ws + WS_CTL) + CW_BAR, MISC + 8);
#define IN(p) (lo <= (p) && (p) < hi)
#define SEAM(p) do { if ((p) + 1 < hi) { XcdBarrier b_ = bar; asm volatile("" : "+s"(b_.bar)); xcd_barrier(b_); } } while (0)

    if (IN(0)) { p0_weights(F); p0_tables(F); p0_mod(F); SEAM(0); }
    if (IN(1)) { p1_norm0(F); SEAM(1); }

    for (int l = 0; l < DEPTH; ++l) {
        const int pb = NPRE + l * NLP;
        if (pb + NLP <= lo || pb >= hi) continue;
        if (IN(pb + 0)) {
            refresh(F); KArgs A = kargs(); unsigned char* ws = A->ws;
            pg8::Dims g{D, D, D}; pg8::TileOrder S; S.init(ws + WS_H, D, ws + WS_WIN + l * SZ_WIN, D, M, IN_W, F.G, F.bx);
            pg8::EpiProj E{(bf16_t*)(ws + WS_QKV), (bf16_t*)(ws + WS_P2), A->out + OUT_CK + (size_t)l * 256 * 1024, A->out + OUT_CV + (size_t)l * 256 * 1024};
            pg8::gemm_phase<pg8::EpiProj, pg8::TileOrder, true>(F.lds, g, S, E);
            SEAM(pb + 0);
        }
        if (IN(pb + 1)) {
            refresh(F); KArgs A = kargs(); unsigned char* ws = A->ws;
            pg8::Dims g{512, P2W, 512}; pg8::TileOrder S; S.init(ws + WS_WF, 512, (bf16_t*)(ws + WS_P2) + P2_F, P2W, 1024, M, F.G, F.bx);
            pg8::EpiTT E{(bf16_t*)(ws + WS_TT), (bf16_t*)(ws + WS_TTL)};
            pg8::gemm_phase<pg8::EpiTT, pg8::TileOrder, true>(F.lds, g, S, E);
            SEAM(pb + 1);
        }
        if (IN(pb + 2)) {
            {
                refresh(F); KArgs A = kargs(); unsigned char* ws = A->ws;
                pg8::Dims g{2048, 2048, 2048};
                pg8::BatchOrder S{(const char*)(ws + WS_TW1024), (const char*)(ws + WS_TTL), (size_t)256 * 2048 * 2, (size_t)256 * 2048 * 2, (size_t)512 * 2048 * 2, 4, 2, 2, F.G, F.bx, 32};
                pg8::EpiFour2 E{(bf16_t*)(ws + WS_OBR), 0.00276213586400995f};
                pg8::gemm_phase<pg8::EpiFour2, pg8::BatchOrder, false>(F.lds, g, S, E);
            }
            {
                refresh(F); KArgs A = kargs(); unsigned char* ws = A->ws;
                pg8::Dims g{512, 512, 512};
                pg8::BatchOrder S{(const char*)(ws + WS_TW256), (const char*)(ws + WS_TT), (size_t)256 * 512 * 2, (size_t)256 * 512 * 2, (size_t)512 * 512 * 2, 1, 2, 32, F.G, (F.bx + F.G - 16) % F.G, 0};
                pg8::EpiFour2 E{(bf16_t*)(ws + WS_OBR), 0.005524271728019903f};
                pg8::gemm_phase<pg8::EpiFour2, pg8::BatchOrder, false>(F.lds, g, S, E);
            }
            {
                refresh(F); KArgs A = kargs(); unsigned char* ws = A->ws;
                const bf16_t* QKV = (const bf16_t*)(ws + WS_QKV); bf16_t* OBR = (bf16_t*)(ws + WS_OBR);
                for (int u = F.bx; u < 256; u += F.G) {
                    const int b = u >> 3, h = u & 7;
                    const bf16_t* Qb = QKV + (size_t)(b * 256) * 1024 + h * 128;
                    __syncthreads();
                    att::body<false>(Qb, Qb + (size_t)M * 1024, Qb + (size_t)2 * M * 1024, 4, nullptr, nullptr, 4, OBR + (size_t)(b * 256) * D + OB_A + h * 128, F.ldsg, 0, 0);
                }
            }
            {
                refresh(F); KArgs A = kargs(); unsigned char* ws = A->ws;
                const bf16_t* QKV = (const bf16_t*)(ws + WS_QKV); bf16_t* OBR = (bf16_t*)(ws + WS_OBR);
                for (int u = (F.bx + F.G - 80) % F.G; u < 64; u += F.G) {
                    const int j = u & 3, h = (u >> 2) & 7, b = u >> 5;
                    const int kr0 = j == 0 ? 0 : (j == 1 ? 0 : (j == 2 ? 4 : 8)), nt0 = (j == 0 || j == 3) ? 8 : 12;
                    __syncthreads();
                    { const int t = fresh_tid(); if (t < 465) ((float*)(F.ldsg + att::OFF_RPB))[t] = A->in[I_RPB][(l * 8 + h) * 465 + t] * (1.0f / att::SCALE); }
                    __syncthreads();
                    const size_t r0 = (size_t)M_CTX + b * 1024;
                    const bf16_t* Qb = QKV + (r0 + 256 * j) * 1024 + h * 128;
                    const bf16_t* K0 = QKV + (size_t)M * 1024 + (r0 + kr0 * 64) * 1024 + h * 128;
                    const bf16_t* K1 = (const bf16_t*)(ws + WS_CK) + ((size_t)(b * 4 + l) * 512) * 1024 + h * 128;
                    const bf16_t* V1 = (const bf16_t*)(ws + WS_CV) + ((size_t)(b * 4 + l) * 512) * 1024 + h * 128;
                    att::body<true>(Qb, K0, K0 + (size_t)M * 1024, nt0, K1, V1, nt0 + 8, OBR + (r0 + 256 * j) * D + OB_A + h * 128, F.ldsg, kr0, 4 * j);
                }
                __syncthreads();
            }
            {
                refresh(F); KArgs A = kargs();
                for (int u = F.G - 1 - F.bx; u < 320; u += F.G) sg_unit(F, A, l, u);
            }
            SEAM(pb + 2);
        }
        if (IN(pb + 3)) {
            { refresh(F); KArgs A = kargs(); unsigned char* ws = A->ws; const bf16_t* wbr = (const bf16_t*)(ws + WS_WBR + l * SZ_WSQ); bf16_t* OBR = (bf16_t*)(ws + WS_OBR);
              pg8::Dims g{D, D, 1024}; pg8::TileOrder S; S.init(OBR + OB_A, D, wbr + OB_A, D, M, D, F.G, F.bx);
              pg8::EpiBranch<0> E{(const bf16_t*)(ws + WS_P2) + P2_GA, (float*)(ws + WS_MIX), (bf16_t*)(ws + WS_MRG)}; pg8::gemm_phase<pg8::EpiBranch<0>, pg8::TileOrder, false>(F.lds, g, S, E); }
            { refresh(F); KArgs A = kargs(); unsigned char* ws = A->ws; const bf16_t* wbr = (const bf16_t*)(ws + WS_WBR + l * SZ_WSQ); bf16_t* OBR = (bf16_t*)(ws + WS_OBR);
              pg8::Dims g{D, D, 512}; pg8::TileOrder S; S.init(OBR + OB_F, D, wbr + OB_F, D, M, D, F.G, F.bx);
              pg8::EpiBranch<1> E{(const bf16_t*)(ws + WS_P2) + P2_GF, (float*)(ws + WS_MIX), (bf16_t*)(ws + WS_MRG)}; pg8::gemm_phase<pg8::EpiBranch<1>, pg8::TileOrder, false>(F.lds, g, S, E); }
            { refresh(F); KArgs A = kargs(); unsigned char* ws = A->ws; const bf16_t* wbr = (const bf16_t*)(ws + WS_WBR + l * SZ_WSQ); bf16_t* OBR = (bf16_t*)(ws + WS_OBR);
              pg8::Dims g{D, D, 512}; pg8::TileOrder S; S.init(OBR + OB_C, D, wbr + OB_C, D, M, D, F.G, F.bx);
              pg8::EpiBranch<2> E{(const bf16_t*)(ws + WS_P2) + P2_GC, (float*)(ws + WS_MIX), (bf16_t*)(ws + WS_MRG)}; pg8::gemm_phase<pg8::EpiBranch<2>, pg8::TileOrder, false>(F.lds, g, S, E); }
            SEAM(pb + 3);
        }
        if (IN(pb + 4)) {
            refresh(F); KArgs A = kargs(); unsigned char* ws = A->ws;
            pg8::Dims g{D, D, D}; pg8::TileOrder S; S.init(ws + WS_MRG, D, ws + WS_WOUT + l * SZ_WSQ, D, M, D, F.G, F.bx);
            pg8::EpiF32 E{(float*)(ws + WS_MIX), D}; pg8::gemm_phase<pg8::EpiF32, pg8::TileOrder, false>(F.lds, g, S, E);
            SEAM(pb + 4);
        }
        if (IN(pb + 5)) {
            thin_phase(F, I_GPOSTMIX, l, 2 * D, I_GPREMLP, l, 4 * D, 3 * D);
            SEAM(pb + 5);
        }
        if (IN(pb + 6)) {
            refresh(F); KArgs A = kargs(); unsigned char* ws = A->ws;
            pg8::Dims g{D, D, D}; pg8::TileOrder S; S.init(ws + WS_H, D, ws + WS_W1 + l * SZ_W1, D, M, D_FF, F.G, F.bx);
            pg8::EpiRelu2 E{(bf16_t*)(ws + WS_FF1), D_FF}; pg8::gemm_phase<pg8::EpiRelu2, pg8::TileOrder, true>(F.lds, g, S, E);
            SEAM(pb + 6);
        }
        if (IN(pb + 7)) {
            refresh(F); KArgs A = kargs(); unsigned char* ws = A->ws;
            pg8::Dims g{D_FF, D_FF, D_FF}; pg8::TileOrder S; S.init(ws + WS_FF1, D_FF, ws + WS_W2 + l * SZ_W1, D_FF, M, D, F.G, F.bx);
            pg8::EpiF32 E{(float*)(ws + WS_MIX), D}; pg8::gemm_phase<pg8::EpiF32, pg8::TileOrder, false>(F.lds, g, S, E);
            SEAM(pb + 7);
        }
        if (IN(pb + 8)) {
            const bool nx = l + 1 < DEPTH;
            thin_phase(F, I_GPOSTMLP, l, 5 * D, nx ? I_GPREMIX : -1, nx ? l + 1 : l, 1 * D, 0);
            SEAM(pb + 8);
        }
    }
#undef IN
#undef SEAM
}

extern "C" void kernel_launch(void* const* d_in, const int* in_sizes, int n_in, void* d_out, int out_size, void* d_ws, size_t ws_size, hipStream_t stream) {
    static int grid = 0;
    if (grid == 0) {
        if (n_in != 23 || out_size != (int)(OUT_CV + (size_t)32 * 4 * 256 * 1024) || ws_size < WS_END) {
            fprintf(stderr, "kernel_launch: shape mismatch: n_in %d out %d ws %zu (need %zu); nothing launched\n", n_in, out_size, ws_size, (size_t)WS_END); grid = -1; return; }
        int dev = 0, cus = 0, per_cu = 0;
        if (hipGetDevice(&dev) != hipSuccess || hipDeviceGetAttribute(&cus, hipDeviceAttributeMultiprocessorCount, dev) != hipSuccess) { fprintf(stderr, "kernel_launch: device query failed\n"); grid = -1; return; }
        if (hipFuncSetAttribute((const void*)fwd, hipFuncAttributeMaxDynamicSharedMemorySize, LDS_BYTES) != hipSuccess) { fprintf(stderr, "kernel_launch: hipFuncSetAttribute failed\n"); grid = -1; return; }
        if (hipOccupancyMaxActiveBlocksPerMultiprocessor(&per_cu, (const void*)fwd, 512, LDS_BYTES) != hipSuccess || per_cu < 1)
            fprintf(stderr, "kernel_launch: note: occupancy query reports %d workgroups per CU\n", per_cu);
        (void)hipGetLastError();
        grid = cus;
    }
    if (grid < 0) return;
    if (hipMemsetAsync((char*)d_ws + WS_CTL, 0, CTL_BYTES, stream) != hipSuccess) { fprintf(stderr, "kernel_launch: memset failed\n"); return; }
    Args a{};
    for (int i = 0; i < 23; ++i) a.in[i] = (const float*)d_in[i];
    a.out = (float*)d_out; a.ws = (unsigned char*)d_ws;
#if MK_PER_PHASE
    for (int p = 0; p < NPH; ++p) { a.ph_lo = p; a.ph_hi = p + 1; hipLaunchKernelGGL(fwd, dim3(grid), dim3(512), LDS_BYTES, stream, a); }
#else
    a.ph_lo = 0; a.ph_hi = NPH; hipLaunchKernelGGL(fwd, dim3(grid), dim3(512), LDS_BYTES, stream, a);
#endif
    const hipError_t le = hipPeekAtLastError();
    if (le != hipSuccess) fprintf(stderr, "kernel_launch: launch failed: %s\n", hipGetErrorName(le));
}
```

Baseline: 6.954 ms.

## Balance square GEMM phases across 256 CUs with split-K for latent tiles

Replaces the three sequential branch GEMMs with one fused phase that uses a fixed 256-workgroup schedule. Context tiles are split across K segments that accumulate into T. Latent tiles are split-K four ways into fp32 slabs, which a new merge phase sums before the output projection. The w_out and MLP2 GEMMs use the same balanced split-K schedule and write context rows as bf16 and latent rows as slabs that thin_phase reduces, with row loads software-pipelined. This targets wave-quantization tail imbalance (40 row tiles x 8 column tiles on 256 CUs), at the cost of an extra phase barrier, extra slab traffic, and a hard requirement of exactly 256 CUs.

```diff
diff --git a/kernel.hip b/kernel.hip
--- a/kernel.hip
+++ b/kernel.hip
@@ -47,8 +47,10 @@
 constexpr size_t WS_TTL = WS_TT + (size_t)32 * 4 * 128 * 512 * 2;
 constexpr size_t WS_OBR = WS_TT + (size_t)M * 1024 * 2;
 constexpr size_t WS_MRG = WS_OBR + (size_t)M * D * 2;
-constexpr size_t WS_MIX = WS_MRG + (size_t)M * D * 2;
-constexpr size_t WS_END = WS_MIX + (size_t)M * D * 4;
+constexpr size_t WS_T = WS_MRG + (size_t)M * D * 2;
+constexpr size_t WS_SLAB = WS_T + (size_t)M_CTX * D * 4;
+constexpr size_t WS_MIXB = WS_SLAB + (size_t)4 * M_LAT * D * 4;
+constexpr size_t WS_END = WS_MIXB + (size_t)M_CTX * D * 2;
 static_assert((size_t)M * D_FF * 2 <= (size_t)3 * M * 1024 * 2 + (size_t)M * P2W * 2, "FF1 overlay fits");
 constexpr int CW_BAR = 4096;
 
@@ -74,26 +76,36 @@
 __host__ __device__ __forceinline__ void stage_rc(int b, int& R, int& C) { const int st = b / 1024, sb = b % 1024, swz = sb ^ (((sb >> 9) & 1) << 5); R = (st >> 1) * 16 + swz / 64; C = (st & 1) * 32 + (swz % 64) / 2; }
 __host__ __device__ __forceinline__ int perm32(int rho) { const int n = rho >> 4, i = rho & 15; return 8 * (i >> 2) + 4 * n + (i & 3); }
 
-struct Unit { int pm, pn; const char* a; const char* b; };
+struct Unit { int pm, pn; const char* a; const char* b; int nt, aux; };
 struct Dims { int lda, ldb, K; };
 
 struct TileOrder {
-    const char* A; const char* Bt; size_t tA, tB; int nM, nN, nwg, G, c;
-    __device__ __forceinline__ void init(const void* A_, size_t lda, const void* Bt_, size_t ldb, int M_, int N_, int G_, int c_) {
-        A = (const char*)A_; Bt = (const char*)Bt_; tA = (size_t)BM * lda * 2; tB = (size_t)BM * ldb * 2; nM = M_ / BM; nN = N_ / BM; nwg = nM * nN; G = G_; c = c_; }
+    const char* A; const char* Bt; size_t tA, tB; int nM, nN, nwg, G, c, nt;
+    __device__ __forceinline__ void init(const void* A_, size_t lda, const void* Bt_, size_t ldb, int M_, int N_, int K_, int G_, int c_) {
+        A = (const char*)A_; Bt = (const char*)Bt_; tA = (size_t)BM * lda * 2; tB = (size_t)BM * ldb * 2; nM = M_ / BM; nN = N_ / BM; nwg = nM * nN; G = G_; c = c_; nt = K_ / BK; }
     __device__ __forceinline__ bool next(int i, Unit& u) const {
         const long L = (long)i * G + c; if (c < 0 || L >= nwg) return false;
         int wgid = (int)L; { const int q = nwg / NXCD, r = nwg % NXCD, xcd = wgid % NXCD, off = wgid / NXCD; wgid = (xcd < r ? xcd * (q + 1) : r * (q + 1) + (xcd - r) * q) + off; }
         const int nig = WGM * nN, gid = wgid / nig, fm = gid * WGM, gsz = (nM - fm) < WGM ? (nM - fm) : WGM;
-        u.pm = fm + ((wgid % nig) % gsz); u.pn = (wgid % nig) / gsz; u.a = A + (size_t)u.pm * tA; u.b = Bt + (size_t)u.pn * tB; return true;
+        u.pm = fm + ((wgid % nig) % gsz); u.pn = (wgid % nig) / gsz; u.a = A + (size_t)u.pm * tA; u.b = Bt + (size_t)u.pn * tB; u.nt = nt; u.aux = 0; return true;
     }
 };
 struct BatchOrder {
-    const char* A; const char* Bt; size_t tA, tB, bB; int nM, nN, nB, G, c, rt0;
+    const char* A; const char* Bt; size_t tA, tB, bB; int nM, nN, nB, G, c, rt0, nt;
     __device__ __forceinline__ bool next(int i, Unit& u) const {
         const long L = (long)i * G + c; if (c < 0 || L >= (long)nB * nM * nN) return false;
         const int b = (int)L / (nM * nN), r = (int)L % (nM * nN), pm = r / nN, pn = r % nN;
-        u.a = A + (size_t)pm * tA; u.b = Bt + (size_t)b * bB + (size_t)pn * tB; u.pm = rt0 + b * nM + pm; u.pn = pn; return true;
+        u.a = A + (size_t)pm * tA; u.b = Bt + (size_t)b * bB + (size_t)pn * tB; u.pm = rt0 + b * nM + pm; u.pn = pn; u.nt = nt; u.aux = 0; return true;
+    }
+};
+template <int NSEG, int K1, int K2, int K3> struct BalOrder {
+    const char* A; const char* Bt; size_t tA, tB; int c, ntq;
+    __device__ __forceinline__ bool next(int i, Unit& u) const {
+        const int x = c & 7, s = c >> 3;
+        if (i < NSEG) { const int k0 = i == 0 ? 0 : (i == 1 ? K1 : K2), k1 = i == 0 ? K1 : (i == 1 ? K2 : K3);
+            u.pm = 4 * x + (s >> 3); u.pn = s & 7; u.a = A + (size_t)u.pm * tA + (size_t)k0 * (BK * 2); u.b = Bt + (size_t)u.pn * tB + (size_t)k0 * (BK * 2); u.nt = k1 - k0; u.aux = i; return true; }
+        if (i == NSEG) { const int q = s & 3; u.pm = 32 + x; u.pn = s >> 2; u.a = A + (size_t)u.pm * tA + (size_t)q * ntq * (BK * 2); u.b = Bt + (size_t)u.pn * tB + (size_t)q * ntq * (BK * 2); u.nt = ntq; u.aux = NSEG + q; return true; }
+        return false;
     }
 };
 
@@ -177,11 +189,14 @@
                 for (int bj = 0; bj < 2; ++bj) *(u32x4*)(rowp + bj * HALF) = pack8(acc[ai][bj][m][0] * scale, acc[ai][bj][m][1] * scale); }
     }
 };
-template <int SEG> struct EpiBranch {
+struct EpiBranch {
     static constexpr bool PERM = true;
-    const bf16_t* gate; float* T; bf16_t* MRG;
+    const bf16_t* P2; float* T; bf16_t* MRG; float* SLAB;
     __device__ __forceinline__ void operator()(const Acc& acc, const Unit& u, int wr, int wc, int fr, int fq) const {
-        const int row0 = u.pm * BM + wr * 64 + fr, col0 = u.pn * BM + wc * 32 + 8 * fq;
+        const int row0 = u.pm * BM + wr * 64 + fr, col0 = u.pn * BM + wc * 32 + 8 * fq, aux = u.aux;
+        const int seg = aux < 3 ? aux : (aux < 5 ? 0 : aux - 4);
+        const bf16_t* gate = P2 + (seg == 0 ? P2_GA : (seg == 1 ? P2_GF : P2_GC));
+        float* dst = aux < 3 ? T : SLAB + (size_t)(aux - 3) * M_LAT * D - (size_t)M_CTX * D;
 #pragma unroll
         for (int ai = 0; ai < 2; ++ai)
 #pragma unroll
@@ -191,10 +206,26 @@
                     const u32x4 gw = *(const u32x4*)(gate + row * P2W + col);
                     f32x4 v0 = acc[ai][bj][m][0], v1 = acc[ai][bj][m][1];
                     v0 = v0 * (f32x4){bflo(gw.x), bfhi(gw.x), bflo(gw.y), bfhi(gw.y)}; v1 = v1 * (f32x4){bflo(gw.z), bfhi(gw.z), bflo(gw.w), bfhi(gw.w)};
-                    float* tp = T + row * D + col;
-                    if (SEG > 0) { v0 = v0 + *(const f32x4*)tp; v1 = v1 + *(const f32x4*)(tp + 4); }
-                    if (SEG < 2) { *(f32x4*)tp = v0; *(f32x4*)(tp + 4) = v1; }
+                    float* tp = dst + row * D + col;
+                    if (aux == 1 || aux == 2) { v0 = v0 + *(const f32x4*)tp; v1 = v1 + *(const f32x4*)(tp + 4); }
+                    if (aux != 2) { *(f32x4*)tp = v0; *(f32x4*)(tp + 4) = v1; }
                     else *(u32x4*)(MRG + row * D + col) = pack8(v0, v1); } }
+    }
+};
+struct EpiOut {
+    static constexpr bool PERM = true;
+    bf16_t* MIXB; float* SLAB;
+    __device__ __forceinline__ void operator()(const Acc& acc, const Unit& u, int wr, int wc, int fr, int fq) const {
+        const int row0 = u.pm * BM + wr * 64 + fr, col0 = u.pn * BM + wc * 32 + 8 * fq, aux = u.aux;
+        float* dst = SLAB + (size_t)(aux - 1) * M_LAT * D - (size_t)M_CTX * D;
+#pragma unroll
+        for (int ai = 0; ai < 2; ++ai)
+#pragma unroll
+            for (int m = 0; m < 4; ++m) { const size_t row = (size_t)(row0 + ai * HALF + m * 16);
+#pragma unroll
+                for (int bj = 0; bj < 2; ++bj) { const int col = col0 + bj * HALF;
+                    if (aux == 0) *(u32x4*)(MIXB + row * D + col) = pack8(acc[ai][bj][m][0], acc[ai][bj][m][1]);
+                    else { float* tp = dst + row * D + col; *(f32x4*)tp = acc[ai][bj][m][0]; *(f32x4*)(tp + 4) = acc[ai][bj][m][1]; } } }
     }
 };
 struct EpiF32 {
@@ -233,7 +264,6 @@
 __device__ __forceinline__ void gemm_phase(LAS unsigned char* lds, const Dims g, const Sched& S, const Epi& E) {
     int tid_ = threadIdx.x; asm volatile("" : "+v"(tid_));
     const int tid = tid_, wid = __builtin_amdgcn_readfirstlane(tid >> 6), lane = tid & 63, wr = wid >> 2, wc = wid & 3, fr = lane & 15, fq = lane >> 4;
-    const int nt = g.K / BK;
     unsigned voffA[2], voffB[2];
 #pragma unroll
     for (int i = 0; i < 2; ++i) { int R, C; stage_rc(tid * 16 + i * 8192, R, C); const int Rb = Epi::PERM ? ((R & ~31) + perm32(R & 31)) : R;
@@ -275,6 +305,7 @@
     for (;;) {
         const bool has_next = S.next(ui + 1, nxt);
         const char* nA = has_next ? nxt.a : cA; const char* nB = has_next ? nxt.b : cB;
+        const int nt = cur.nt;
         for (int t = 0; t < nt; t += 2) {
             const bool last = (t == nt - 2);
             const char* a1 = cA + (size_t)(t + 1) * kstep;
@@ -541,7 +572,7 @@
 
 struct Args { const float* in[23]; float* out; unsigned char* ws; int ph_lo, ph_hi; };
 enum { I_XP = 0, I_XS, I_CK, I_CV, I_C, I_CCTX, I_WADA, I_BADA, I_GPREMIX, I_GPOSTMIX, I_GPREMLP, I_GPOSTMLP, I_WIN, I_RPB, I_GSGU, I_WSP, I_BSP, I_WBRA, I_WBRF, I_WBRC, I_WOUT, I_W1, I_W2 };
-constexpr int NPRE = 2, NLP = 9, NPH = NPRE + DEPTH * NLP;
+constexpr int NPRE = 2, NLP = 10, NPH = NPRE + DEPTH * NLP;
 
 struct Frame {
     LAS unsigned char* lds; char* ldsg;
@@ -631,11 +662,21 @@
 }
 
 __device__ __forceinline__ int mod_index(int m) { return m < M_CTX ? 0 : 1 + ((m - M_CTX) >> 10); }
+__device__ __forceinline__ void load_row_f32(f32x4 (&v)[8], const float* row, int lane) {
+#pragma unroll
+    for (int j = 0; j < 4; ++j) { const f32x4* p = (const f32x4*)(row + 8 * (lane + 64 * j)); v[2 * j] = p[0]; v[2 * j + 1] = p[1]; }
+}
+__device__ __forceinline__ void store_row_f32(float* row, const f32x4 (&v)[8], int lane) {
+#pragma unroll
+    for (int j = 0; j < 4; ++j) { f32x4* p = (f32x4*)(row + 8 * (lane + 64 * j)); p[0] = v[2 * j]; p[1] = v[2 * j + 1]; }
+}
 __device__ __forceinline__ void norm_mod_store(const f32x4 (&v)[8], float rstd, const float* g, const float* sc, const float* sh, bf16_t* hrow, int lane) {
 #pragma unroll
-    for (int j = 0; j < 8; ++j) { const int c4 = lane + 64 * j; const f32x4 gg = ((const f32x4*)g)[c4], s1 = ((const f32x4*)sc)[c4], s0 = ((const f32x4*)sh)[c4];
-        const f32x4 h = v[j] * rstd * gg * (1.0f + s1) + s0;
-        u32x2 w; w.x = cvt_pk_bf16(h[0], h[1]); w.y = cvt_pk_bf16(h[2], h[3]); ((u32x2*)hrow)[c4] = w; }
+    for (int j = 0; j < 4; ++j) { const int c = 8 * (lane + 64 * j);
+        f32x4 h[2];
+#pragma unroll
+        for (int e = 0; e < 2; ++e) { const f32x4 gg = *(const f32x4*)(g + c + 4 * e), s1 = *(const f32x4*)(sc + c + 4 * e), s0 = *(const f32x4*)(sh + c + 4 * e); h[e] = v[2 * j + e] * rstd * gg * (1.0f + s1) + s0; }
+        *(u32x4*)(hrow + c) = pg8::pack8(h[0], h[1]); }
 }
 __device__ __forceinline__ float sumsq8(const f32x4 (&v)[8], int lane) {
     float s = 0.f;
@@ -650,38 +691,65 @@
     const float* xp = A->in[I_XP]; const float* xs = A->in[I_XS]; const float* gpm = A->in[I_GPREMIX]; float* out = A->out;
     for (int m = gw; m < M; m += NGW) {
         const float* src = m < M_CTX ? xp + (size_t)m * D : xs + (size_t)(m - M_CTX) * D;
-        f32x4 v[8];
-#pragma unroll
-        for (int j = 0; j < 8; ++j) v[j] = ((const f32x4*)src)[F.lane + 64 * j];
+        f32x4 v[8]; load_row_f32(v, src, F.lane);
         const float rstd = __builtin_amdgcn_rsqf(sumsq8(v, F.lane) * (1.0f / D) + RMS_EPS);
-        float* xo = out + (size_t)m * D;
-#pragma unroll
-        for (int j = 0; j < 8; ++j) ((f32x4*)xo)[F.lane + 64 * j] = v[j];
+        store_row_f32(out + (size_t)m * D, v, F.lane);
         const float* mv = MOD + (size_t)mod_index(m) * 12288;
         norm_mod_store(v, rstd, gpm, mv + 1 * D, mv + 0 * D, H + (size_t)m * D, F.lane);
+    }
+}
+__device__ __forceinline__ void load_y(f32x4 (&y)[8], int m, const bf16_t* MIXB, const float* SLAB, int lane) {
+    if (m < M_CTX) {
+        const bf16_t* r = MIXB + (size_t)m * D;
+#pragma unroll
+        for (int j = 0; j < 4; ++j) { const u32x4 w = *(const u32x4*)(r + 8 * (lane + 64 * j));
+            y[2 * j] = (f32x4){bflo(w.x), bfhi(w.x), bflo(w.y), bfhi(w.y)}; y[2 * j + 1] = (f32x4){bflo(w.z), bfhi(w.z), bflo(w.w), bfhi(w.w)}; }
+    } else {
+        const float* r = SLAB + (size_t)(m - M_CTX) * D;
+        load_row_f32(y, r, lane);
+#pragma unroll
+        for (int q = 1; q < 4; ++q) { f32x4 t[8]; load_row_f32(t, r + (size_t)q * M_LAT * D, lane);
+#pragma unroll
+            for (int j = 0; j < 8; ++j) y[j] = y[j] + t[j]; }
     }
 }
 __device__ __forceinline__ void thin_phase(Frame& F, int i_gpost, int l, int gate_off, int i_gnext, int ln, int sc_off, int sh_off) {
     refresh(F); KArgs A = kargs();
     const int gw = F.bx * 8 + F.wave, NGW = F.G * 8;
-    bf16_t* H = (bf16_t*)(A->ws + WS_H); const float* Y = (const float*)(A->ws + WS_MIX); float* out = A->out;
+    bf16_t* H = (bf16_t*)(A->ws + WS_H); const bf16_t* MIXB = (const bf16_t*)(A->ws + WS_MIXB); const float* SLAB = (const float*)(A->ws + WS_SLAB); float* out = A->out;
     const float* g_post = A->in[i_gpost] + l * D; const float* modc = (const float*)(A->ws + WS_MOD) + (size_t)l * 3 * 12288;
     const float* g_next = i_gnext >= 0 ? A->in[i_gnext] + ln * D : nullptr; const float* modn = (const float*)(A->ws + WS_MOD) + (size_t)ln * 3 * 12288;
-    for (int m = gw; m < M; m += NGW) {
-        const int mi = mod_index(m);
-        const float* yr = Y + (size_t)m * D; float* xr = out + (size_t)m * D;
-        f32x4 y[8], x[8];
-#pragma unroll
-        for (int j = 0; j < 8; ++j) { y[j] = ((const f32x4*)yr)[F.lane + 64 * j]; x[j] = ((const f32x4*)xr)[F.lane + 64 * j]; }
-        const float r1 = __builtin_amdgcn_rsqf(sumsq8(y, F.lane) * (1.0f / D) + RMS_EPS);
-        const float* gt = modc + (size_t)mi * 12288 + gate_off;
-#pragma unroll
-        for (int j = 0; j < 8; ++j) { const int c4 = F.lane + 64 * j; x[j] = x[j] + ((const f32x4*)gt)[c4] * (y[j] * r1 * ((const f32x4*)g_post)[c4]); ((f32x4*)xr)[c4] = x[j]; }
-        if (g_next) {
-            const float r2 = __builtin_amdgcn_rsqf(sumsq8(x, F.lane) * (1.0f / D) + RMS_EPS);
-            const float* mv = modn + (size_t)mi * 12288;
-            norm_mod_store(x, r2, g_next, mv + sc_off, mv + sh_off, H + (size_t)m * D, F.lane);
-        }
+    f32x4 xa[8], ya[8], xb[8], yb[8];
+    int m = gw;
+    if (m < M) { load_row_f32(xa, out + (size_t)m * D, F.lane); load_y(ya, m, MIXB, SLAB, F.lane); }
+#define THIN_ROW(X, Y, mm) do { const int mi = mod_index(mm); float* xr = out + (size_t)(mm) * D; \
+        const float r1 = __builtin_amdgcn_rsqf(sumsq8(Y, F.lane) * (1.0f / D) + RMS_EPS); \
+        const float* gt = modc + (size_t)mi * 12288 + gate_off; \
+        _Pragma("unroll") for (int j = 0; j < 4; ++j) _Pragma("unroll") for (int e = 0; e < 2; ++e) { const int c = 8 * (F.lane + 64 * j) + 4 * e; \
+            X[2 * j + e] = X[2 * j + e] + *(const f32x4*)(gt + c) * (Y[2 * j + e] * r1 * *(const f32x4*)(g_post + c)); } \
+        store_row_f32(xr, X, F.lane); \
+        if (g_next) { const float r2 = __builtin_amdgcn_rsqf(sumsq8(X, F.lane) * (1.0f / D) + RMS_EPS); const float* mv = modn + (size_t)mi * 12288; \
+            norm_mod_store(X, r2, g_next, mv + sc_off, mv + sh_off, H + (size_t)(mm) * D, F.lane); } } while (0)
+    while (m < M) {
+        const int m1 = m + NGW;
+        if (m1 < M) { load_row_f32(xb, out + (size_t)m1 * D, F.lane); load_y(yb, m1, MIXB, SLAB, F.lane); }
+        THIN_ROW(xa, ya, m);
+        if (m1 >= M) break;
+        const int m2 = m1 + NGW;
+        if (m2 < M) { load_row_f32(xa, out + (size_t)m2 * D, F.lane); load_y(ya, m2, MIXB, SLAB, F.lane); }
+        THIN_ROW(xb, yb, m1);
+        m = m2;
+    }
+#undef THIN_ROW
+}
+__device__ __forceinline__ void merge_latent(Frame& F) {
+    refresh(F); KArgs A = kargs();
+    const float* SLAB = (const float*)(A->ws + WS_SLAB); bf16_t* MRG = (bf16_t*)(A->ws + WS_MRG) + (size_t)M_CTX * D;
+    for (int i = F.bx * 512 + F.tid; i < M_LAT * D / 8; i += F.G * 512) {
+        f32x4 a = ((const f32x4*)SLAB)[2 * i], b = ((const f32x4*)SLAB)[2 * i + 1];
+#pragma unroll
+        for (int q = 1; q < 4; ++q) { const f32x4* p = (const f32x4*)(SLAB + (size_t)q * M_LAT * D); a = a + p[2 * i]; b = b + p[2 * i + 1]; }
+        ((u32x4*)MRG)[i] = pg8::pack8(a, b);
     }
 }
 
@@ -755,14 +823,14 @@
         if (pb + NLP <= lo || pb >= hi) continue;
         if (IN(pb + 0)) {
             refresh(F); KArgs A = kargs(); unsigned char* ws = A->ws;
-            pg8::Dims g{D, D, D}; pg8::TileOrder S; S.init(ws + WS_H, D, ws + WS_WIN + l * SZ_WIN, D, M, IN_W, F.G, F.bx);
+            pg8::Dims g{D, D, D}; pg8::TileOrder S; S.init(ws + WS_H, D, ws + WS_WIN + l * SZ_WIN, D, M, IN_W, D, F.G, F.bx);
             pg8::EpiProj E{(bf16_t*)(ws + WS_QKV), (bf16_t*)(ws + WS_P2), A->out + OUT_CK + (size_t)l * 256 * 1024, A->out + OUT_CV + (size_t)l * 256 * 1024};
             pg8::gemm_phase<pg8::EpiProj, pg8::TileOrder, true>(F.lds, g, S, E);
             SEAM(pb + 0);
         }
         if (IN(pb + 1)) {
             refresh(F); KArgs A = kargs(); unsigned char* ws = A->ws;
-            pg8::Dims g{512, P2W, 512}; pg8::TileOrder S; S.init(ws + WS_WF, 512, (bf16_t*)(ws + WS_P2) + P2_F, P2W, 1024, M, F.G, F.bx);
+            pg8::Dims g{512, P2W, 512}; pg8::TileOrder S; S.init(ws + WS_WF, 512, (bf16_t*)(ws + WS_P2) + P2_F, P2W, 1024, M, 512, F.G, F.bx);
             pg8::EpiTT E{(bf16_t*)(ws + WS_TT), (bf16_t*)(ws + WS_TTL)};
             pg8::gemm_phase<pg8::EpiTT, pg8::TileOrder, true>(F.lds, g, S, E);
             SEAM(pb + 1);
@@ -771,14 +839,14 @@
             {
                 refresh(F); KArgs A = kargs(); unsigned char* ws = A->ws;
                 pg8::Dims g{2048, 2048, 2048};
-                pg8::BatchOrder S{(const char*)(ws + WS_TW1024), (const char*)(ws + WS_TTL), (size_t)256 * 2048 * 2, (size_t)256 * 2048 * 2, (size_t)512 * 2048 * 2, 4, 2, 2, F.G, F.bx, 32};
+                pg8::BatchOrder S{(const char*)(ws + WS_TW1024), (const char*)(ws + WS_TTL), (size_t)256 * 2048 * 2, (size_t)256 * 2048 * 2, (size_t)512 * 2048 * 2, 4, 2, 2, F.G, F.bx, 32, 32};
                 pg8::EpiFour2 E{(bf16_t*)(ws + WS_OBR), 0.00276213586400995f};
                 pg8::gemm_phase<pg8::EpiFour2, pg8::BatchOrder, false>(F.lds, g, S, E);
             }
             {
                 refresh(F); KArgs A = kargs(); unsigned char* ws = A->ws;
                 pg8::Dims g{512, 512, 512};
-                pg8::BatchOrder S{(const char*)(ws + WS_TW256), (const char*)(ws + WS_TT), (size_t)256 * 512 * 2, (size_t)256 * 512 * 2, (size_t)512 * 512 * 2, 1, 2, 32, F.G, (F.bx + F.G - 16) % F.G, 0};
+                pg8::BatchOrder S{(const char*)(ws + WS_TW256), (const char*)(ws + WS_TT), (size_t)256 * 512 * 2, (size_t)256 * 512 * 2, (size_t)512 * 512 * 2, 1, 2, 32, F.G, (F.bx + F.G - 16) % F.G, 0, 8};
                 pg8::EpiFour2 E{(bf16_t*)(ws + WS_OBR), 0.005524271728019903f};
                 pg8::gemm_phase<pg8::EpiFour2, pg8::BatchOrder, false>(F.lds, g, S, E);
             }
@@ -817,43 +885,44 @@
             SEAM(pb + 2);
         }
         if (IN(pb + 3)) {
-            { refresh(F); KArgs A = kargs(); unsigned char* ws = A->ws; const bf16_t* wbr = (const bf16_t*)(ws + WS_WBR + l * SZ_WSQ); bf16_t* OBR = (bf16_t*)(ws + WS_OBR);
-              pg8::Dims g{D, D, 1024}; pg8::TileOrder S; S.init(OBR + OB_A, D, wbr + OB_A, D, M, D, F.G, F.bx);
-              pg8::EpiBranch<0> E{(const bf16_t*)(ws + WS_P2) + P2_GA, (float*)(ws + WS_MIX), (bf16_t*)(ws + WS_MRG)}; pg8::gemm_phase<pg8::EpiBranch<0>, pg8::TileOrder, false>(F.lds, g, S, E); }
-            { refresh(F); KArgs A = kargs(); unsigned char* ws = A->ws; const bf16_t* wbr = (const bf16_t*)(ws + WS_WBR + l * SZ_WSQ); bf16_t* OBR = (bf16_t*)(ws + WS_OBR);
-              pg8::Dims g{D, D, 512}; pg8::TileOrder S; S.init(OBR + OB_F, D, wbr + OB_F, D, M, D, F.G, F.bx);
-              pg8::EpiBranch<1> E{(const bf16_t*)(ws + WS_P2) + P2_GF, (float*)(ws + WS_MIX), (bf16_t*)(ws + WS_MRG)}; pg8::gemm_phase<pg8::EpiBranch<1>, pg8::TileOrder, false>(F.lds, g, S, E); }
-            { refresh(F); KArgs A = kargs(); unsigned char* ws = A->ws; const bf16_t* wbr = (const bf16_t*)(ws + WS_WBR + l * SZ_WSQ); bf16_t* OBR = (bf16_t*)(ws + WS_OBR);
-              pg8::Dims g{D, D, 512}; pg8::TileOrder S; S.init(OBR + OB_C, D, wbr + OB_C, D, M, D, F.G, F.bx);
-              pg8::EpiBranch<2> E{(const bf16_t*)(ws + WS_P2) + P2_GC, (float*)(ws + WS_MIX), (bf16_t*)(ws + WS_MRG)}; pg8::gemm_phase<pg8::EpiBranch<2>, pg8::TileOrder, false>(F.lds, g, S, E); }
+            refresh(F); KArgs A = kargs(); unsigned char* ws = A->ws;
+            pg8::Dims g{D, D, D};
+            typedef pg8::BalOrder<3, 16, 24, 32> BO3; BO3 S{(const char*)(ws + WS_OBR), (const char*)(ws + WS_WBR + l * SZ_WSQ), (size_t)256 * D * 2, (size_t)256 * D * 2, F.bx, 8};
+            pg8::EpiBranch E{(const bf16_t*)(ws + WS_P2), (float*)(ws + WS_T), (bf16_t*)(ws + WS_MRG), (float*)(ws + WS_SLAB)};
+            pg8::gemm_phase<pg8::EpiBranch, BO3, false>(F.lds, g, S, E);
             SEAM(pb + 3);
         }
-        if (IN(pb + 4)) {
+        if (IN(pb + 4)) { merge_latent(F); SEAM(pb + 4); }
+        if (IN(pb + 5)) {
             refresh(F); KArgs A = kargs(); unsigned char* ws = A->ws;
-            pg8::Dims g{D, D, D}; pg8::TileOrder S; S.init(ws + WS_MRG, D, ws + WS_WOUT + l * SZ_WSQ, D, M, D, F.G, F.bx);
-            pg8::EpiF32 E{(float*)(ws + WS_MIX), D}; pg8::gemm_phase<pg8::EpiF32, pg8::TileOrder, false>(F.lds, g, S, E);
-            SEAM(pb + 4);
-        }
-        if (IN(pb + 5)) {
+            pg8::Dims g{D, D, D};
+            typedef pg8::BalOrder<1, 32, 0, 0> BO1; BO1 S{(const char*)(ws + WS_MRG), (const char*)(ws + WS_WOUT + l * SZ_WSQ), (size_t)256 * D * 2, (size_t)256 * D * 2, F.bx, 8};
+            pg8::EpiOut E{(bf16_t*)(ws + WS_MIXB), (float*)(ws + WS_SLAB)};
+            pg8::gemm_phase<pg8::EpiOut, BO1, false>(F.lds, g, S, E);
+            SEAM(pb + 5);
+        }
+        if (IN(pb + 6)) {
             thin_phase(F, I_GPOSTMIX, l, 2 * D, I_GPREMLP, l, 4 * D, 3 * D);
-            SEAM(pb + 5);
-        }
-        if (IN(pb + 6)) {
-            refresh(F); KArgs A = kargs(); unsigned char* ws = A->ws;
-            pg8::Dims g{D, D, D}; pg8::TileOrder S; S.init(ws + WS_H, D, ws + WS_W1 + l * SZ_W1, D, M, D_FF, F.G, F.bx);
-            pg8::EpiRelu2 E{(bf16_t*)(ws + WS_FF1), D_FF}; pg8::gemm_phase<pg8::EpiRelu2, pg8::TileOrder, true>(F.lds, g, S, E);
             SEAM(pb + 6);
         }
         if (IN(pb + 7)) {
             refresh(F); KArgs A = kargs(); unsigned char* ws = A->ws;
-            pg8::Dims g{D_FF, D_FF, D_FF}; pg8::TileOrder S; S.init(ws + WS_FF1, D_FF, ws + WS_W2 + l * SZ_W1, D_FF, M, D, F.G, F.bx);
-            pg8::EpiF32 E{(float*)(ws + WS_MIX), D}; pg8::gemm_phase<pg8::EpiF32, pg8::TileOrder, false>(F.lds, g, S, E);
+            pg8::Dims g{D, D, D}; pg8::TileOrder S; S.init(ws + WS_H, D, ws + WS_W1 + l * SZ_W1, D, M, D_FF, D, F.G, F.bx);
+            pg8::EpiRelu2 E{(bf16_t*)(ws + WS_FF1), D_FF}; pg8::gemm_phase<pg8::EpiRelu2, pg8::TileOrder, true>(F.lds, g, S, E);
             SEAM(pb + 7);
         }
         if (IN(pb + 8)) {
+            refresh(F); KArgs A = kargs(); unsigned char* ws = A->ws;
+            pg8::Dims g{D_FF, D_FF, D_FF};
+            typedef pg8::BalOrder<1, 128, 0, 0> BO1; BO1 S{(const char*)(ws + WS_FF1), (const char*)(ws + WS_W2 + l * SZ_W1), (size_t)256 * D_FF * 2, (size_t)256 * D_FF * 2, F.bx, 32};
+            pg8::EpiOut E{(bf16_t*)(ws + WS_MIXB), (float*)(ws + WS_SLAB)};
+            pg8::gemm_phase<pg8::EpiOut, BO1, false>(F.lds, g, S, E);
+            SEAM(pb + 8);
+        }
+        if (IN(pb + 9)) {
             const bool nx = l + 1 < DEPTH;
             thin_phase(F, I_GPOSTMLP, l, 5 * D, nx ? I_GPREMIX : -1, nx ? l + 1 : l, 1 * D, 0);
-            SEAM(pb + 8);
+            SEAM(pb + 9);
         }
     }
 #undef IN
@@ -871,6 +940,7 @@
         if (hipOccupancyMaxActiveBlocksPerMultiprocessor(&per_cu, (const void*)fwd, 512, LDS_BYTES) != hipSuccess || per_cu < 1)
             fprintf(stderr, "kernel_launch: note: occupancy query reports %d workgroups per CU\n", per_cu);
         (void)hipGetLastError();
+        if (cus != 256) { fprintf(stderr, "kernel_launch: built for a 256-CU device (got %d); nothing launched\n", cus); grid = -1; return; }
         grid = cus;
     }
     if (grid < 0) return;
```

Result: faster. 6.381 ms (-8.2%).
